# Performance work log

Hardware: AMD Instinct MI355X
Metric: run time of the kernel (lower is better)

## Reference

```python
"""One inference step of a hybrid diffusion / flow-matching backbone (4 interleaved layers).

Layer i uses token mixer (i mod 4): 0 differential attention, 1 bidirectional mLSTM,
2 2-D neighbourhood attention, 3 windowed GQA with sink logits. Every layer is followed by
a squared-ReLU MLP. Each sub-layer is wrapped in sandwich RMSNorm with adaLN shift/scale/gate
from SiLU(cond) @ w_mod[i] (cond = c for latents, learned c_ctx for context tokens).
Context tokens form an un-noised prefix that reads only context; latents read context + latents.

Inputs:
  x_prompt (BATCH, SEQ, D_MODEL)          context tokens of new requests (group i)
  x_sample (DEC_BATCH, DEC_SEQ, D_MODEL)  noisy latent grid tokens (group ii), row=t//64, col=t%64
  cache_a_k, cache_a_v (DEC_BATCH, N_LAYERS_A, PAST_LEN, A_HEADS, 2*A_HALF_DIM)
  state_b_C (DEC_BATCH, N_LAYERS_B, 2, B_HEADS, B_DV, B_DK)   final context mLSTM states (fwd, bwd)
  state_b_n (DEC_BATCH, N_LAYERS_B, 2, B_HEADS, B_DK)
  state_b_m (DEC_BATCH, N_LAYERS_B, 2, B_HEADS)
  cache_c_k, cache_c_v (DEC_BATCH, N_LAYERS_C, PAST_LEN, C_HEADS, C_HEAD_DIM)
  cache_d_k, cache_d_v (DEC_BATCH, N_LAYERS_D, PAST_LEN, D_KV_HEADS, D_HEAD_DIM)
  c (DEC_BATCH, D_MODEL) conditioning vectors; then weights (c_ctx first).
Returns (y_prompt, y_sample, new_a_k, new_a_v, new_b_C, new_b_n, new_b_m, new_c_k, new_c_v, new_d_k, new_d_v):
  y_prompt (BATCH, SEQ, D_MODEL), y_sample (DEC_BATCH, DEC_SEQ, D_MODEL),
  new_* = group (i) context tensors in the layout of the matching cache/state input with leading
  dim BATCH and context length SEQ.
"""
import math
import jax, jax.numpy as jnp
from jax import lax
import numpy as np

D_MODEL = 2048
BATCH = 16
SEQ = 256
DEPTH = 4
DEC_BATCH = 4
DEC_SEQ = 1024
PAST_LEN = 512

GRID_W = 64
N_MIXERS = 4
N_LAYERS_A = (DEPTH + N_MIXERS - 1) // N_MIXERS
N_LAYERS_B = (DEPTH + N_MIXERS - 2) // N_MIXERS
N_LAYERS_C = (DEPTH + N_MIXERS - 3) // N_MIXERS
N_LAYERS_D = (DEPTH + N_MIXERS - 4) // N_MIXERS
D_FF = 4 * D_MODEL
N_MOD = 6
RMS_EPS = 1e-6
ROPE_THETA = 10000.0
Q_BLOCK = 128

A_HEADS = 16
A_HALF_DIM = D_MODEL // A_HEADS // 2
A_V_DIM = 2 * A_HALF_DIM

B_HEADS = 8
B_DK = D_MODEL // 2 // B_HEADS
B_DV = D_MODEL // B_HEADS
B_CHUNK = 64
B_IN = 2 * B_HEADS * B_DK + 2 * B_HEADS * B_DV + 4 * B_HEADS

C_HEADS = 16
C_HEAD_DIM = D_MODEL // C_HEADS
NA_ROWS_MAX = 8
NA_COLS = 16
NA_QCOLS = 16
NA_KCOLS = 32

D_HEADS = 32
D_KV_HEADS = 8
D_GROUP = D_HEADS // D_KV_HEADS
D_HEAD_DIM = D_MODEL // D_HEADS
WINDOW = 128


def rmsnorm(x, g):
    xf = x.astype(jnp.float32)
    y = xf * lax.rsqrt(jnp.mean(xf * xf, axis=-1, keepdims=True) + RMS_EPS)
    return (y * g.astype(jnp.float32)).astype(x.dtype)


def adaln_in(x, g, shift, scale):
    return rmsnorm(x, g) * (1.0 + scale) + shift


def modulation(cvec, w, b):
    m = (jax.nn.silu(cvec) @ w + b)[:, None, :]
    return jnp.split(m, N_MOD, axis=-1)


def sqrelu_mlp(h, w1, w2):
    return jnp.square(jax.nn.relu(h @ w1)) @ w2


def rope_half(x, pos):
    half = x.shape[-1] // 2
    inv = ROPE_THETA ** (-jnp.arange(half, dtype=jnp.float32) / half)
    ang = pos.astype(jnp.float32)[:, None] * inv
    ang = ang.reshape((pos.shape[0],) + (1,) * (x.ndim - 3) + (half,))
    cos, sin = jnp.cos(ang).astype(x.dtype), jnp.sin(ang).astype(x.dtype)
    x1, x2 = x[..., :half], x[..., half:]
    return jnp.concatenate([x1 * cos - x2 * sin, x1 * sin + x2 * cos], axis=-1)


def axial_rope(x):
    t = jnp.arange(x.shape[1])
    d = x.shape[-1] // 2
    return jnp.concatenate([rope_half(x[..., :d], t // GRID_W), rope_half(x[..., d:], t % GRID_W)], axis=-1)


def map_query_blocks(fn, q):
    B, T = q.shape[:2]
    nb = T // Q_BLOCK
    qb = jnp.swapaxes(q.reshape((B, nb, Q_BLOCK) + q.shape[2:]), 0, 1)
    out = lax.map(fn, (qb, jnp.arange(nb)))
    return jnp.swapaxes(out, 0, 1).reshape((B, T) + out.shape[3:])


def softmax_attn_block(qb, k, v):
    s = jnp.einsum('bqhd,bkhd->bhqk', qb, k, preferred_element_type=jnp.float32) * (qb.shape[-1] ** -0.5)
    p = jax.nn.softmax(s, axis=-1)
    return jnp.einsum('bhqk,bkhd->bqhd', p.astype(v.dtype), v)


def diff_split(h, w_in):
    B, T, _ = h.shape
    q, k, v = jnp.split(h @ w_in, 3, axis=-1)
    return (q.reshape(B, T, A_HEADS, 2, A_HALF_DIM), k.reshape(B, T, A_HEADS, 2, A_HALF_DIM),
            v.reshape(B, T, A_HEADS, A_V_DIM))


def diff_lambda(lam_p, lam_init):
    lp = lam_p.astype(jnp.float32)
    return jnp.exp(jnp.sum(lp[0] * lp[1], -1)) - jnp.exp(jnp.sum(lp[2] * lp[3], -1)) + lam_init


def diff_core(qb, k, v, lam):
    s = jnp.einsum('bqhjd,bkhjd->bhjqk', qb, k, preferred_element_type=jnp.float32) * (A_HALF_DIM ** -0.5)
    p = jax.nn.softmax(s, axis=-1)
    a = p[:, :, 0] - lam[None, :, None, None] * p[:, :, 1]
    return jnp.einsum('bhqk,bkhd->bqhd', a.astype(v.dtype), v)


def diff_out(o, subln, lam_init, w_out):
    B, T = o.shape[:2]
    return (rmsnorm(o, subln) * (1.0 - lam_init)).reshape(B, T, -1) @ w_out


def diff_attn_context(h, w_in, w_out, lam_p, subln, lam_init):
    B, T, _ = h.shape
    q, k, v = diff_split(h, w_in)
    lam = diff_lambda(lam_p, lam_init)
    o = map_query_blocks(lambda a: diff_core(a[0], k, v, lam), q)
    return diff_out(o, subln, lam_init, w_out), k.reshape(B, T, A_HEADS, A_V_DIM), v


def diff_attn_latent(h, ck, cv, w_in, w_out, lam_p, subln, lam_init):
    B, T, _ = h.shape
    q, k, v = diff_split(h, w_in)
    q, k = axial_rope(q), axial_rope(k)
    kk = jnp.concatenate([ck.reshape(B, ck.shape[1], A_HEADS, 2, A_HALF_DIM).astype(k.dtype), k], axis=1)
    vv = jnp.concatenate([cv.astype(v.dtype), v], axis=1)
    lam = diff_lambda(lam_p, lam_init)
    o = map_query_blocks(lambda a: diff_core(a[0], kk, vv, lam), q)
    return diff_out(o, subln, lam_init, w_out)


def mlstm_chunked(q, k, v, ig, lf, C0, n0, m0):
    B, T = q.shape[:2]
    L = B_CHUNK
    nc = T // L

    def to_chunks(a):
        return jnp.swapaxes(a.reshape((B, nc, L) + a.shape[2:]), 0, 1)

    xs = (to_chunks(q), to_chunks(k), to_chunks(v), to_chunks(ig), to_chunks(lf))
    causal = jnp.tril(jnp.ones((L, L), dtype=bool))

    def step(carry, xc):
        C, n, m = carry
        qc, kc, vc, ic, fc = xc
        b = jnp.cumsum(fc, axis=1)
        dm = b[:, :, None, :] - b[:, None, :, :] + ic[:, None, :, :]
        dm = jnp.where(causal[None, :, :, None], dm, -jnp.inf)
        inter = b + m[:, None, :]
        m_t = jnp.maximum(inter, jnp.max(dm, axis=2))
        w = jnp.exp(dm - m_t[:, :, None, :])
        a_in = jnp.exp(inter - m_t)
        sw = jnp.einsum('bthd,bshd->btsh', qc, kc, preferred_element_type=jnp.float32) * w
        num = (jnp.einsum('btsh,bshv->bthv', sw, vc, preferred_element_type=jnp.float32)
               + a_in[..., None] * jnp.einsum('bhvd,bthd->bthv', C, qc, preferred_element_type=jnp.float32))
        den = jnp.sum(sw, axis=2) + a_in * jnp.einsum('bhd,bthd->bth', n, qc, preferred_element_type=jnp.float32)
        h = num / jnp.maximum(jnp.abs(den), jnp.exp(-m_t))[..., None]
        wl, al = w[:, -1], a_in[:, -1]
        C_new = al[..., None, None] * C + jnp.einsum('bsh,bshv,bshd->bhvd', wl, vc, kc, preferred_element_type=jnp.float32)
        n_new = al[..., None] * n + jnp.einsum('bsh,bshd->bhd', wl, kc, preferred_element_type=jnp.float32)
        return (C_new, n_new, m_t[:, -1]), h

    init = (C0.astype(jnp.float32), n0.astype(jnp.float32), m0.astype(jnp.float32))
    (C, n, m), hs = lax.scan(step, init, xs)
    hs = jnp.swapaxes(hs, 0, 1).reshape(B, T, B_HEADS, B_DV)
    return hs, C, n, m


def mlstm_proj(h, w_in, gate_bias):
    B, T, _ = h.shape
    qk, vd = B_HEADS * B_DK, B_HEADS * B_DV
    q, k, v, o, g = jnp.split(h @ w_in, [qk, 2 * qk, 2 * qk + vd, 2 * qk + 2 * vd], axis=-1)
    q = q.reshape(B, T, B_HEADS, B_DK) * (B_DK ** -0.5)
    k = k.reshape(B, T, B_HEADS, B_DK)
    v = v.reshape(B, T, B_HEADS, B_DV)
    g = g.astype(jnp.float32).reshape(B, T, 4, B_HEADS) + gate_bias.astype(jnp.float32)
    return q, k, v, o, g


def _rev(a, d):
    return a if d == 0 else jnp.flip(a, axis=1)


def mlstm_bidir(q, k, v, g, C0, n0, m0):
    hsum, Cs, ns, ms = 0.0, [], [], []
    for d in range(2):
        ig = g[:, :, 2 * d]
        lf = jax.nn.log_sigmoid(g[:, :, 2 * d + 1])
        hd, Cd, nd, md = mlstm_chunked(_rev(q, d), _rev(k, d), _rev(v, d), _rev(ig, d), _rev(lf, d),
                                       C0[:, d], n0[:, d], m0[:, d])
        hsum = hsum + _rev(hd, d)
        Cs.append(Cd); ns.append(nd); ms.append(md)
    return hsum, jnp.stack(Cs, axis=1), jnp.stack(ns, axis=1), jnp.stack(ms, axis=1)


def mlstm_out(hsum, o, norm_w, w_out):
    B, T = hsum.shape[:2]
    hn = rmsnorm(hsum.astype(o.dtype), norm_w.reshape(B_HEADS, B_DV))
    return (hn.reshape(B, T, -1) * jax.nn.sigmoid(o)) @ w_out


def mlstm_context(h, w_in, gate_bias, norm_w, w_out):
    B = h.shape[0]
    q, k, v, o, g = mlstm_proj(h, w_in, gate_bias)
    C0 = jnp.zeros((B, 2, B_HEADS, B_DV, B_DK), jnp.float32)
    n0 = jnp.zeros((B, 2, B_HEADS, B_DK), jnp.float32)
    m0 = jnp.zeros((B, 2, B_HEADS), jnp.float32)
    hsum, C, n, m = mlstm_bidir(q, k, v, g, C0, n0, m0)
    return mlstm_out(hsum, o, norm_w, w_out), C, n, m


def mlstm_latent(h, C0, n0, m0, w_in, gate_bias, norm_w, w_out):
    q, k, v, o, g = mlstm_proj(h, w_in, gate_bias)
    hsum, _, _, _ = mlstm_bidir(q, k, v, g, C0, n0, m0)
    return mlstm_out(hsum, o, norm_w, w_out)


def na_split(h, w_in):
    B, T, _ = h.shape
    q, k, v = jnp.split(h @ w_in, 3, axis=-1)
    return tuple(a.reshape(B, T, C_HEADS, C_HEAD_DIM) for a in (q, k, v))


def na_context(h, w_in, w_out):
    B, T, _ = h.shape
    q, k, v = na_split(h, w_in)
    o = map_query_blocks(lambda a: softmax_attn_block(a[0], k, v), q)
    return o.reshape(B, T, -1) @ w_out, k, v


def na_latent(h, ck, cv, w_in, w_out, rpb):
    B, T, _ = h.shape
    rows = T // GRID_W
    kh = min(NA_ROWS_MAX, rows)
    q, k, v = na_split(h, w_in)
    ck, cv = ck.astype(k.dtype), cv.astype(v.dtype)
    qg = q.reshape(B, rows, GRID_W, C_HEADS, C_HEAD_DIM)
    kg = k.reshape(B, rows, GRID_W, C_HEADS, C_HEAD_DIM)
    vg = v.reshape(B, rows, GRID_W, C_HEADS, C_HEAD_DIM)
    ncb = GRID_W // NA_QCOLS
    col0 = np.clip(np.arange(ncb) * NA_QCOLS - NA_COLS // 2, 0, GRID_W - NA_KCOLS)
    kcols = col0[:, None] + np.arange(NA_KCOLS)
    qcols = np.arange(ncb)[:, None] * NA_QCOLS + np.arange(NA_QCOLS)
    cstart = np.clip(qcols - NA_COLS // 2, 0, GRID_W - NA_COLS)
    col_ok = (kcols[:, None, :] >= cstart[..., None]) & (kcols[:, None, :] < cstart[..., None] + NA_COLS)
    dcol = np.clip(kcols[:, None, :] - qcols[..., None], -(NA_COLS - 1), NA_COLS - 1) + NA_COLS - 1
    bias_col = rpb.astype(jnp.float32)[:, :, dcol]
    n_nb = kh * NA_KCOLS
    scale = C_HEAD_DIM ** -0.5

    def row_fn(a):
        qr, r = a
        r0 = jnp.clip(r - kh // 2, 0, rows - kh)
        kr = lax.dynamic_slice_in_dim(kg, r0, kh, axis=1)[:, :, kcols]
        vr = lax.dynamic_slice_in_dim(vg, r0, kh, axis=1)[:, :, kcols]
        qb = qr.reshape(B, ncb, NA_QCOLS, C_HEADS, C_HEAD_DIM)
        s_nb = jnp.einsum('bjqhd,bijkhd->bhjqik', qb, kr, preferred_element_type=jnp.float32) * scale
        drow = r0 + jnp.arange(kh) - r + NA_ROWS_MAX - 1
        bias = jnp.transpose(jnp.take(bias_col, drow, axis=1), (0, 2, 3, 1, 4))
        s_nb = jnp.where(col_ok[:, :, None, :], s_nb + bias, -jnp.inf)
        s_ctx = jnp.einsum('bjqhd,bkhd->bhjqk', qb, ck, preferred_element_type=jnp.float32) * scale
        p = jax.nn.softmax(jnp.concatenate([s_nb.reshape(B, C_HEADS, ncb, NA_QCOLS, n_nb), s_ctx], axis=-1), axis=-1)
        p = p.astype(v.dtype)
        p_nb = p[..., :n_nb].reshape(B, C_HEADS, ncb, NA_QCOLS, kh, NA_KCOLS)
        o = (jnp.einsum('bhjqik,bijkhd->bjqhd', p_nb, vr)
             + jnp.einsum('bhjqk,bkhd->bjqhd', p[..., n_nb:], cv))
        return o.reshape(B, GRID_W, C_HEADS, C_HEAD_DIM)

    o = lax.map(row_fn, (jnp.swapaxes(qg, 0, 1), jnp.arange(rows)))
    return jnp.swapaxes(o, 0, 1).reshape(B, T, -1) @ w_out


def gqa_split(h, w_in):
    B, T, _ = h.shape
    q, k, v = jnp.split(h @ w_in, [D_HEADS * D_HEAD_DIM, (D_HEADS + D_KV_HEADS) * D_HEAD_DIM], axis=-1)
    return (q.reshape(B, T, D_KV_HEADS, D_GROUP, D_HEAD_DIM), k.reshape(B, T, D_KV_HEADS, D_HEAD_DIM),
            v.reshape(B, T, D_KV_HEADS, D_HEAD_DIM))


def sink_probs(s, sk):
    skb = sk[None, :, :, None, None]
    m = jnp.maximum(jnp.max(s, axis=-1, keepdims=True), skb)
    e = jnp.exp(s - m)
    return e / (jnp.sum(e, axis=-1, keepdims=True) + jnp.exp(skb - m))


def gqa_context(h, w_in, w_out, sink):
    B, T, _ = h.shape
    q, k, v = gqa_split(h, w_in)
    sk = sink.astype(jnp.float32).reshape(D_KV_HEADS, D_GROUP)

    def blk(a):
        s = jnp.einsum('bqhgd,bkhd->bhgqk', a[0], k, preferred_element_type=jnp.float32) * (D_HEAD_DIM ** -0.5)
        return jnp.einsum('bhgqk,bkhd->bqhgd', sink_probs(s, sk).astype(v.dtype), v)

    o = map_query_blocks(blk, q)
    return o.reshape(B, T, -1) @ w_out, k, v


def gqa_latent(h, ck, cv, w_in, w_out, sink):
    B, T, _ = h.shape
    q, k, v = gqa_split(h, w_in)
    q, k = axial_rope(q), axial_rope(k)
    ck, cv = ck.astype(k.dtype), cv.astype(v.dtype)
    pad = ((0, 0), (Q_BLOCK, Q_BLOCK), (0, 0), (0, 0))
    kp, vp = jnp.pad(k, pad), jnp.pad(v, pad)
    band = 3 * Q_BLOCK
    sk = sink.astype(jnp.float32).reshape(D_KV_HEADS, D_GROUP)
    scale = D_HEAD_DIM ** -0.5

    def blk(a):
        qb, bi = a
        kb = lax.dynamic_slice_in_dim(kp, bi * Q_BLOCK, band, axis=1)
        vb = lax.dynamic_slice_in_dim(vp, bi * Q_BLOCK, band, axis=1)
        qpos = bi * Q_BLOCK + jnp.arange(Q_BLOCK)
        kpos = (bi - 1) * Q_BLOCK + jnp.arange(band)
        valid = (kpos[None, :] >= 0) & (kpos[None, :] < T) & (jnp.abs(qpos[:, None] - kpos[None, :]) <= WINDOW)
        s_loc = jnp.einsum('bqhgd,bkhd->bhgqk', qb, kb, preferred_element_type=jnp.float32) * scale
        s_loc = jnp.where(valid, s_loc, -jnp.inf)
        s_ctx = jnp.einsum('bqhgd,bkhd->bhgqk', qb, ck, preferred_element_type=jnp.float32) * scale
        p = sink_probs(jnp.concatenate([s_loc, s_ctx], axis=-1), sk).astype(v.dtype)
        return (jnp.einsum('bhgqk,bkhd->bqhgd', p[..., :band], vb)
                + jnp.einsum('bhgqk,bkhd->bqhgd', p[..., band:], cv))

    o = map_query_blocks(blk, q)
    return o.reshape(B, T, -1) @ w_out


def setup_inputs(seed: int = 0) -> dict:
    key = jax.random.key(seed)
    ks = jax.random.split(key, 40)
    D = D_MODEL

    def nrm(i, shape, s=1.0):
        return s * jax.random.normal(ks[i], shape, jnp.float32)

    return {
        'x_prompt': nrm(0, (BATCH, SEQ, D)),
        'x_sample': nrm(1, (DEC_BATCH, DEC_SEQ, D)),
        'cache_a_k': nrm(2, (DEC_BATCH, N_LAYERS_A, PAST_LEN, A_HEADS, A_V_DIM)),
        'cache_a_v': nrm(3, (DEC_BATCH, N_LAYERS_A, PAST_LEN, A_HEADS, A_V_DIM)),
        'state_b_C': nrm(4, (DEC_BATCH, N_LAYERS_B, 2, B_HEADS, B_DV, B_DK)),
        'state_b_n': nrm(5, (DEC_BATCH, N_LAYERS_B, 2, B_HEADS, B_DK)),
        'state_b_m': nrm(6, (DEC_BATCH, N_LAYERS_B, 2, B_HEADS)),
        'cache_c_k': nrm(7, (DEC_BATCH, N_LAYERS_C, PAST_LEN, C_HEADS, C_HEAD_DIM)),
        'cache_c_v': nrm(8, (DEC_BATCH, N_LAYERS_C, PAST_LEN, C_HEADS, C_HEAD_DIM)),
        'cache_d_k': nrm(9, (DEC_BATCH, N_LAYERS_D, PAST_LEN, D_KV_HEADS, D_HEAD_DIM)),
        'cache_d_v': nrm(10, (DEC_BATCH, N_LAYERS_D, PAST_LEN, D_KV_HEADS, D_HEAD_DIM)),
        'c': nrm(11, (DEC_BATCH, D)),
        'c_ctx': nrm(12, (D,)),
        'w_mod': nrm(13, (DEPTH, D, N_MOD * D), 0.5 * D ** -0.5),
        'b_mod': nrm(14, (DEPTH, N_MOD * D), 0.01),
        'g_norm': 1.0 + nrm(15, (DEPTH, 4, D), 0.05),
        'w_ff1': nrm(16, (DEPTH, D, D_FF), D ** -0.5),
        'w_ff2': nrm(17, (DEPTH, D_FF, D), D_FF ** -0.5),
        'a_w_in': nrm(18, (N_LAYERS_A, D, 3 * A_HEADS * A_V_DIM), D ** -0.5),
        'a_w_out': nrm(19, (N_LAYERS_A, A_HEADS * A_V_DIM, D), (A_HEADS * A_V_DIM) ** -0.5),
        'a_lambda': nrm(20, (N_LAYERS_A, 4, A_HEADS, A_HALF_DIM), 0.1),
        'a_subln': 1.0 + nrm(21, (N_LAYERS_A, A_V_DIM), 0.05),
        'b_w_in': nrm(22, (N_LAYERS_B, D, B_IN), D ** -0.5),
        'b_gate_bias': nrm(23, (N_LAYERS_B, 4, B_HEADS), 0.1) + jnp.array([0.0, 3.0, 0.0, 3.0], jnp.float32)[None, :, None],
        'b_w_out': nrm(24, (N_LAYERS_B, B_HEADS * B_DV, D), (B_HEADS * B_DV) ** -0.5),
        'b_norm': 1.0 + nrm(25, (N_LAYERS_B, B_HEADS * B_DV), 0.05),
        'c_w_in': nrm(26, (N_LAYERS_C, D, 3 * C_HEADS * C_HEAD_DIM), D ** -0.5),
        'c_w_out': nrm(27, (N_LAYERS_C, C_HEADS * C_HEAD_DIM, D), (C_HEADS * C_HEAD_DIM) ** -0.5),
        'c_rpb': nrm(28, (N_LAYERS_C, C_HEADS, 2 * NA_ROWS_MAX - 1, 2 * NA_COLS - 1), 0.5),
        'd_w_in': nrm(29, (N_LAYERS_D, D, (D_HEADS + 2 * D_KV_HEADS) * D_HEAD_DIM), D ** -0.5),
        'd_w_out': nrm(30, (N_LAYERS_D, D_HEADS * D_HEAD_DIM, D), (D_HEADS * D_HEAD_DIM) ** -0.5),
        'd_sink': nrm(31, (N_LAYERS_D, D_HEADS)),
    }


def reference(x_prompt, x_sample, cache_a_k, cache_a_v, state_b_C, state_b_n, state_b_m,
              cache_c_k, cache_c_v, cache_d_k, cache_d_v, c, c_ctx, w_mod, b_mod, g_norm,
              w_ff1, w_ff2, a_w_in, a_w_out, a_lambda, a_subln, b_w_in, b_gate_bias, b_w_out,
              b_norm, c_w_in, c_w_out, c_rpb, d_w_in, d_w_out, d_sink):
    xp, xs = x_prompt, x_sample
    a_k, a_v, b_C, b_n, b_m, c_k, c_v, d_k, d_v = [], [], [], [], [], [], [], [], []
    for i in range(DEPTH):
        kind, j = i % N_MIXERS, i // N_MIXERS
        mod_p = modulation(c_ctx[None, :], w_mod[i], b_mod[i])
        mod_s = modulation(c, w_mod[i], b_mod[i])
        hp = adaln_in(xp, g_norm[i, 0], mod_p[0], mod_p[1])
        hs = adaln_in(xs, g_norm[i, 0], mod_s[0], mod_s[1])
        if kind == 0:
            lam_init = 0.8 - 0.6 * math.exp(-0.3 * i)
            yp, kc, vc = diff_attn_context(hp, a_w_in[j], a_w_out[j], a_lambda[j], a_subln[j], lam_init)
            ys = diff_attn_latent(hs, cache_a_k[:, j], cache_a_v[:, j], a_w_in[j], a_w_out[j],
                                  a_lambda[j], a_subln[j], lam_init)
            a_k.append(kc); a_v.append(vc)
        elif kind == 1:
            yp, Cc, nc_, mc = mlstm_context(hp, b_w_in[j], b_gate_bias[j], b_norm[j], b_w_out[j])
            ys = mlstm_latent(hs, state_b_C[:, j], state_b_n[:, j], state_b_m[:, j],
                              b_w_in[j], b_gate_bias[j], b_norm[j], b_w_out[j])
            b_C.append(Cc); b_n.append(nc_); b_m.append(mc)
        elif kind == 2:
            yp, kc, vc = na_context(hp, c_w_in[j], c_w_out[j])
            ys = na_latent(hs, cache_c_k[:, j], cache_c_v[:, j], c_w_in[j], c_w_out[j], c_rpb[j])
            c_k.append(kc); c_v.append(vc)
        else:
            yp, kc, vc = gqa_context(hp, d_w_in[j], d_w_out[j], d_sink[j])
            ys = gqa_latent(hs, cache_d_k[:, j], cache_d_v[:, j], d_w_in[j], d_w_out[j], d_sink[j])
            d_k.append(kc); d_v.append(vc)
        xp = xp + mod_p[2] * rmsnorm(yp, g_norm[i, 1])
        xs = xs + mod_s[2] * rmsnorm(ys, g_norm[i, 1])
        hp = adaln_in(xp, g_norm[i, 2], mod_p[3], mod_p[4])
        hs = adaln_in(xs, g_norm[i, 2], mod_s[3], mod_s[4])
        xp = xp + mod_p[5] * rmsnorm(sqrelu_mlp(hp, w_ff1[i], w_ff2[i]), g_norm[i, 3])
        xs = xs + mod_s[5] * rmsnorm(sqrelu_mlp(hs, w_ff1[i], w_ff2[i]), g_norm[i, 3])
    return (xp, xs, jnp.stack(a_k, axis=1), jnp.stack(a_v, axis=1), jnp.stack(b_C, axis=1),
            jnp.stack(b_n, axis=1), jnp.stack(b_m, axis=1), jnp.stack(c_k, axis=1),
            jnp.stack(c_v, axis=1), jnp.stack(d_k, axis=1), jnp.stack(d_v, axis=1))
```

## Files before the change

### kernel.hip

```cpp
#include <hip/hip_runtime.h>
#include <cstdio>
#include <cstdint>
#include <cmath>
namespace pg8 {
#define PG8_LAS __attribute__((address_space(3)))
typedef unsigned short bf16_t;
typedef short bf16x8 __attribute__((ext_vector_type(8)));
typedef float f32x4 __attribute__((ext_vector_type(4)));
typedef unsigned u32x4 __attribute__((ext_vector_type(4)));
constexpr int BM = 256, BK = 64, HALF = 128, HTB = HALF * BK * 2  , STAGE_BYTES = 8 * HTB, NXCD = 8, WGM = 8;

__host__ __device__ __forceinline__ int lds_byte(int r, int c) { const int st = (r >> 4) * 2 + (c >> 5), rr = r & 15, cc = c & 31, ob = rr * 64 + cc * 2; return st * 1024 + (ob ^ (((ob >> 9) & 1) << 5)); }
__host__ __device__ __forceinline__ void stage_rc(int b, int& R, int& C) { const int st = b / 1024, sb = b % 1024, swz = sb ^ (((sb >> 9) & 1) << 5); R = (st >> 1) * 16 + swz / 64; C = (st & 1) * 32 + (swz % 64) / 2; }
__host__ __device__ __forceinline__ int perm32(int rho) { const int n = rho >> 4, i = rho & 15; return 8 * (i >> 2) + 4 * n + (i & 3); }

struct Unit { int pm, pn; };
struct Gemm { const bf16_t* A; const bf16_t* Bt; int M, N, K; };

struct StaticOrder {
    int nM, nN, nwg, G, c;
    __host__ __device__ void init(int M, int N, int G_, int c_) { nM = M / BM; nN = N / BM; nwg = nM * nN; G = G_; c = c_; }
    __host__ __device__ bool next(int i, Unit& u) const {
        const long L = (long)i * G + c; if (L >= nwg) return false;
        int wgid = (int)L; { const int q = nwg / NXCD, r = nwg % NXCD, xcd = wgid % NXCD, off = wgid / NXCD; wgid = (xcd < r ? xcd * (q + 1) : r * (q + 1) + (xcd - r) * q) + off; }
        const int nig = WGM * nN, gid = wgid / nig, fm = gid * WGM, gsz = (nM - fm) < WGM ? (nM - fm) : WGM;
        u.pm = fm + ((wgid % nig) % gsz); u.pn = (wgid % nig) / gsz; return true;
    }
    __device__ __forceinline__ void a_ready(const Unit&) const {}
    __device__ __forceinline__ void done(const Unit&) const {}
};

__device__ __forceinline__ unsigned cvt_pk_bf16(float lo, float hi) { unsigned r; asm volatile("v_cvt_pk_bf16_f32 %0, %1, %2" : "=v"(r) : "v"(lo), "v"(hi)); return r; }
typedef float f32x2 __attribute__((ext_vector_type(2)));

struct EpiF32 {
    static constexpr bool PERM = false, AFTER_DRAIN = false;
    float* C; int ldc;
    __device__ __forceinline__ void operator()(const f32x4 (&acc)[2][2][4][2], const Unit& u, int wr, int wc, int fr, int fq) const {
        const int row0 = u.pm * BM + wr * 64 + fr, col0 = u.pn * BM + wc * 32 + 4 * fq;
#pragma unroll
        for (int ai = 0; ai < 2; ++ai)
#pragma unroll
            for (int m = 0; m < 4; ++m) { float* rowp = C + (size_t)(row0 + ai * HALF + m * 16) * ldc + col0;
#pragma unroll
                for (int bj = 0; bj < 2; ++bj)
#pragma unroll
                    for (int n = 0; n < 2; ++n) *(f32x4*)(rowp + bj * HALF + n * 16) = acc[ai][bj][m][n]; }
    }
};
struct EpiSqRelu {
    static constexpr bool PERM = true, AFTER_DRAIN = false;
    bf16_t* O; int ldc;
    __device__ __forceinline__ void operator()(const f32x4 (&acc)[2][2][4][2], const Unit& u, int wr, int wc, int fr, int fq) const {
        const int row0 = u.pm * BM + wr * 64 + fr, col0 = u.pn * BM + wc * 32 + 8 * fq;
#pragma unroll
        for (int ai = 0; ai < 2; ++ai)
#pragma unroll
            for (int m = 0; m < 4; ++m) { bf16_t* rowp = O + (size_t)(row0 + ai * HALF + m * 16) * ldc + col0;
#pragma unroll
                for (int bj = 0; bj < 2; ++bj) { f32x4 v0 = acc[ai][bj][m][0], v1 = acc[ai][bj][m][1];
#pragma unroll
                    for (int e = 0; e < 4; ++e) { const float a = fmaxf(v0[e], 0.f), b = fmaxf(v1[e], 0.f); v0[e] = a * a; v1[e] = b * b; }
                    u32x4 w; w.x = cvt_pk_bf16(v0[0], v0[1]); w.y = cvt_pk_bf16(v0[2], v0[3]); w.z = cvt_pk_bf16(v1[0], v1[1]); w.w = cvt_pk_bf16(v1[2], v1[3]);
                    *(u32x4*)(rowp + bj * HALF) = w; } }
    }
};
struct EpiInProj {
    static constexpr bool PERM = true, AFTER_DRAIN = false;
    bf16_t* O; int ldc;
    float* ck; float* cv;
    int kc0, vc0, kw;
    int rope_cols;
    const float* rtab;
    __device__ __forceinline__ void operator()(const f32x4 (&acc)[2][2][4][2], const Unit& u, int wr, int wc, int fr, int fq) const {
        const int row0 = u.pm * BM + wr * 64 + fr, colt = u.pn * BM, col0 = colt + wc * 32 + 8 * fq;
        float* cdst = nullptr; int ccol = 0;
        if (u.pm < 16 && ck != nullptr) {
            if (colt >= kc0 && colt < kc0 + kw) { cdst = ck; ccol = col0 - kc0; }
            else if (colt >= vc0 && colt < vc0 + kw) { cdst = cv; ccol = col0 - vc0; }
        }
        const bool rope = (u.pm >= 16) && (colt < rope_cols);
#pragma unroll
        for (int ai = 0; ai < 2; ++ai)
#pragma unroll
            for (int m = 0; m < 4; ++m) {
                const int row = row0 + ai * HALF + m * 16;
                bf16_t* rowp = O + (size_t)row * ldc + col0;
                int pos = 0; if (rope) { const int t = row & 1023; pos = (wc & 1) ? (t & 63) : (t >> 6); }
                const f32x4* tb = (const f32x4*)(rtab + (pos * 16 + 8 * (fq & 1)) * 2);
#pragma unroll
                for (int bj = 0; bj < 2; ++bj) { f32x4 v0 = acc[ai][bj][m][0], v1 = acc[ai][bj][m][1];
                    if (rope) {
                        const f32x4 t0 = tb[0], t1 = tb[1], t2 = tb[2], t3 = tb[3];
                        const float cs[8] = {t0[0], t0[2], t1[0], t1[2], t2[0], t2[2], t3[0], t3[2]};
                        const float sn[8] = {t0[1], t0[3], t1[1], t1[3], t2[1], t2[3], t3[1], t3[3]};
#pragma unroll
                        for (int e = 0; e < 4; ++e) {
                            const float a = v0[e], pa = __shfl_xor(a, 32), b = v1[e], pb = __shfl_xor(b, 32);
                            v0[e] = (fq < 2) ? a * cs[e] - pa * sn[e] : pa * sn[e] + a * cs[e];
                            v1[e] = (fq < 2) ? b * cs[4 + e] - pb * sn[4 + e] : pb * sn[4 + e] + b * cs[4 + e];
                        }
                    }
                    u32x4 w; w.x = cvt_pk_bf16(v0[0], v0[1]); w.y = cvt_pk_bf16(v0[2], v0[3]); w.z = cvt_pk_bf16(v1[0], v1[1]); w.w = cvt_pk_bf16(v1[2], v1[3]);
                    *(u32x4*)(rowp + bj * HALF) = w;
                    if (cdst) { float* cp = cdst + (size_t)row * kw + ccol + bj * HALF; *(f32x4*)cp = v0; *(f32x4*)(cp + 4) = v1; }
                } }
    }
};

template <class Epi, class Sched, bool ALIGN_EPI = false, bool SP2 = false>
__device__ __forceinline__ void gemm_phase(PG8_LAS unsigned char* lds, const Gemm g, const Sched& S, const Epi& E) {
    int tid_raw = threadIdx.x; asm volatile("" : "+v"(tid_raw));
    const int tid = tid_raw, wid = __builtin_amdgcn_readfirstlane(tid >> 6), lane = tid & 63, wr = wid >> 2, wc = wid & 3, fr = lane & 15, fq = lane >> 4;
    const int K = g.K, nt = K / BK;
    unsigned voffA[2], voffB[2];
#pragma unroll
    for (int i = 0; i < 2; ++i) { int R, C; stage_rc(tid * 16 + i * 8192, R, C); const int Rb = Epi::PERM ? ((R & ~31) + perm32(R & 31)) : R;
        voffA[i] = (unsigned)(R * K + C) * 2u; voffB[i] = (unsigned)(Rb * K + C) * 2u; }
    const size_t kstep = (size_t)(BK * 2);
    const size_t hstep = (size_t)HALF * K * 2;
    const size_t tstep = 2 * hstep;
    const unsigned ldsw = (unsigned)wid * 1024u;
    const int aoff = lds_byte(wr * 64 + fr, fq * 8), boff = lds_byte(wc * 32 + fr, fq * 8);
#define PG8_SA(b, h) (((b) * 2 + (h)) * HTB)
#define PG8_SB(b, h) ((4 + (b) * 2 + (h)) * HTB)
#define PG8_STAGE(bufoff, gbase, voff) do { _Pragma("unroll") for (int _i = 0; _i < 2; ++_i) \
        __builtin_amdgcn_global_load_lds((const unsigned*)((const char*)(gbase) + (voff)[_i]), (PG8_LAS unsigned*)(lds + (bufoff) + ldsw + _i * 8192), 16, 0, 0); } while (0)
#define PG8_LDA(dst, b, h) do { _Pragma("unroll") for (int m = 0; m < 4; ++m) _Pragma("unroll") for (int k = 0; k < 2; ++k) dst[m][k] = *(const PG8_LAS bf16x8*)(lds + PG8_SA(b, h) + aoff + m * 2048 + k * 1024); } while (0)
#define PG8_LDB(dst, b, h) do { _Pragma("unroll") for (int n = 0; n < 2; ++n) _Pragma("unroll") for (int k = 0; k < 2; ++k) dst[n][k] = *(const PG8_LAS bf16x8*)(lds + PG8_SB(b, h) + boff + n * 2048 + k * 1024); } while (0)
#define PG8_MMA(ai, bj, At, Bt) do { __builtin_amdgcn_s_setprio(1); _Pragma("unroll") for (int m = 0; m < 4; ++m) _Pragma("unroll") for (int n = 0; n < 2; ++n) _Pragma("unroll") for (int k = 0; k < 2; ++k) \
        acc[ai][bj][m][n] = __builtin_amdgcn_mfma_f32_16x16x32_bf16(Bt[n][k], At[m][k], acc[ai][bj][m][n], 0, 0, 0); __builtin_amdgcn_s_setprio(0); } while (0)
#define PG8_WAIT_V(n) asm volatile("s_waitcnt vmcnt(" #n ")" ::: "memory")
#define PG8_WAIT_L(n) asm volatile("s_waitcnt lgkmcnt(" #n ")" ::: "memory")
#define PG8_BAR __builtin_amdgcn_s_barrier()
#define PG8_SCHED __builtin_amdgcn_sched_barrier(0)
    Unit cur, nxt; int ui = 0;
    if (!S.next(0, cur)) return;
    f32x4 acc[2][2][4][2];
#pragma unroll
    for (int a = 0; a < 2; ++a)
#pragma unroll
        for (int b = 0; b < 2; ++b)
#pragma unroll
            for (int m = 0; m < 4; ++m)
#pragma unroll
                for (int n = 0; n < 2; ++n) acc[a][b][m][n] = (f32x4){0.f, 0.f, 0.f, 0.f};
    bf16x8 At[4][2], B0[2][2], B1[2][2];
    const char* cA = (const char*)g.A + (size_t)cur.pm * tstep; const char* cB = (const char*)g.Bt + (size_t)cur.pn * tstep;
    S.a_ready(cur);
    if constexpr (SP2) {
        PG8_STAGE(PG8_SB(0, 0), cB, voffB); PG8_STAGE(PG8_SB(0, 1), cB + hstep, voffB); PG8_STAGE(PG8_SA(0, 0), cA, voffA); PG8_STAGE(PG8_SA(0, 1), cA + hstep, voffA);
        if (wr == 1) PG8_BAR;
        PG8_WAIT_V(2); PG8_BAR;
        PG8_STAGE(PG8_SB(1, 0), cB + kstep, voffB); PG8_STAGE(PG8_SA(1, 0), cA + kstep, voffA); PG8_STAGE(PG8_SB(1, 1), cB + hstep + kstep, voffB);
        PG8_WAIT_V(6); PG8_BAR;
    } else {
        PG8_STAGE(PG8_SB(0, 0), cB, voffB); PG8_STAGE(PG8_SA(0, 0), cA, voffA); PG8_STAGE(PG8_SB(0, 1), cB + hstep, voffB); PG8_STAGE(PG8_SA(0, 1), cA + hstep, voffA);
        if (wr == 1) PG8_BAR;
        PG8_WAIT_V(4); PG8_BAR;
        PG8_STAGE(PG8_SB(1, 0), cB + kstep, voffB); PG8_STAGE(PG8_SA(1, 0), cA + kstep, voffA); PG8_STAGE(PG8_SB(1, 1), cB + hstep + kstep, voffB);
        PG8_WAIT_V(6); PG8_BAR;
    }
    for (;;) {
        const bool has_next = S.next(ui + 1, nxt);
        const char* nA = has_next ? (const char*)g.A + (size_t)nxt.pm * tstep : cA; const char* nB = has_next ? (const char*)g.Bt + (size_t)nxt.pn * tstep : cB;
        for (int t = 0; t < nt; t += 2) {
            const bool last = (t == nt - 2);
            const char* a1 = cA + (size_t)(t + 1) * kstep;
            const char* a2 = last ? nA : cA + (size_t)(t + 2) * kstep; const char* b2 = last ? nB : cB + (size_t)(t + 2) * kstep;
            const char* a3 = a2 + kstep; const char* b3 = b2 + kstep;
            if (last && has_next) S.a_ready(nxt);
            if constexpr (SP2) {
            PG8_LDB(B0, 0, 0); PG8_LDB(B1, 0, 1); PG8_SCHED; PG8_LDA(At, 0, 0); PG8_STAGE(PG8_SA(1, 1), a1 + hstep, voffA);
            PG8_WAIT_V(8); PG8_WAIT_L(0); PG8_BAR; PG8_MMA(0, 0, At, B0); PG8_MMA(0, 1, At, B1); PG8_BAR; PG8_SCHED;
            PG8_LDA(At, 0, 1); PG8_STAGE(PG8_SB(0, 0), b2, voffB); PG8_STAGE(PG8_SB(0, 1), b2 + hstep, voffB); PG8_STAGE(PG8_SA(0, 0), a2, voffA);
            PG8_WAIT_V(8); PG8_WAIT_L(0); PG8_BAR; PG8_MMA(1, 0, At, B0); PG8_MMA(1, 1, At, B1); PG8_BAR; PG8_SCHED;
            PG8_LDB(B0, 1, 0); PG8_LDB(B1, 1, 1); PG8_SCHED; PG8_LDA(At, 1, 0); PG8_STAGE(PG8_SA(0, 1), a2 + hstep, voffA);
            PG8_WAIT_V(8); PG8_WAIT_L(0); PG8_BAR; PG8_MMA(0, 0, At, B0); PG8_MMA(0, 1, At, B1); PG8_BAR; PG8_SCHED;
            PG8_LDA(At, 1, 1); PG8_STAGE(PG8_SB(1, 0), b3, voffB); PG8_STAGE(PG8_SB(1, 1), b3 + hstep, voffB); PG8_STAGE(PG8_SA(1, 0), a3, voffA);
            PG8_WAIT_V(8); PG8_WAIT_L(0); PG8_BAR; PG8_MMA(1, 0, At, B0); PG8_MMA(1, 1, At, B1); PG8_BAR; PG8_SCHED;
            } else {
            PG8_LDB(B0, 0, 0); PG8_SCHED; PG8_LDA(At, 0, 0); PG8_STAGE(PG8_SA(1, 1), a1 + hstep, voffA);
            PG8_WAIT_L(8); PG8_BAR; PG8_WAIT_L(0); PG8_MMA(0, 0, At, B0); PG8_BAR; PG8_SCHED;
            PG8_LDB(B1, 0, 1); PG8_STAGE(PG8_SB(0, 0), b2, voffB);
            PG8_BAR; PG8_WAIT_L(0); PG8_MMA(0, 1, At, B1); PG8_BAR;
            PG8_LDA(At, 0, 1); PG8_STAGE(PG8_SA(0, 0), a2, voffA);
            PG8_BAR; PG8_WAIT_L(0); PG8_MMA(1, 0, At, B0); PG8_BAR; PG8_SCHED;
            PG8_STAGE(PG8_SB(0, 1), b2 + hstep, voffB);
            PG8_WAIT_V(6); PG8_BAR; PG8_MMA(1, 1, At, B1); PG8_BAR;
            PG8_LDB(B0, 1, 0); PG8_SCHED; PG8_LDA(At, 1, 0); PG8_STAGE(PG8_SA(0, 1), a2 + hstep, voffA);
            PG8_WAIT_L(8); PG8_BAR; PG8_WAIT_L(0); PG8_MMA(0, 0, At, B0); PG8_BAR; PG8_SCHED;
            PG8_LDB(B1, 1, 1); PG8_STAGE(PG8_SB(1, 0), b3, voffB);
            PG8_BAR; PG8_WAIT_L(0); PG8_MMA(0, 1, At, B1); PG8_BAR;
            PG8_LDA(At, 1, 1); PG8_STAGE(PG8_SA(1, 0), a3, voffA);
            PG8_BAR; PG8_WAIT_L(0); PG8_MMA(1, 0, At, B0); PG8_BAR; PG8_SCHED;
            PG8_STAGE(PG8_SB(1, 1), b3 + hstep, voffB);
            PG8_WAIT_V(6); PG8_BAR; PG8_MMA(1, 1, At, B1); PG8_BAR;
            }
        }
        if constexpr (ALIGN_EPI) { if (wr == 0) PG8_BAR; }
        if constexpr (!Epi::AFTER_DRAIN) { E(acc, cur, wr, wc, fr, fq); S.done(cur); }
        if (!has_next) break;
#pragma unroll
        for (int a = 0; a < 2; ++a)
#pragma unroll
            for (int b = 0; b < 2; ++b)
#pragma unroll
                for (int m = 0; m < 4; ++m)
#pragma unroll
                    for (int n = 0; n < 2; ++n) acc[a][b][m][n] = (f32x4){0.f, 0.f, 0.f, 0.f};
        cur = nxt; cA = nA; cB = nB; ++ui;
        if constexpr (ALIGN_EPI) { if (wr == 1) PG8_BAR; }
    }
    PG8_WAIT_V(0);
    if constexpr (!ALIGN_EPI) { if (wr == 0) PG8_BAR; }
    PG8_BAR;
    if constexpr (Epi::AFTER_DRAIN) { E.fused(acc, cur, wr, wc, fr, fq, lds, wid, lane); S.done(cur); }
#undef PG8_SA
#undef PG8_SB
#undef PG8_STAGE
#undef PG8_LDA
#undef PG8_LDB
#undef PG8_MMA
#undef PG8_WAIT_V
#undef PG8_WAIT_L
#undef PG8_BAR
#undef PG8_SCHED
}
}

constexpr int NWAVES = 8, NTHR = 512;
constexpr int DM = 2048, NTOK = 8192, NCTX = 4096, DFF = 8192, NLAYER = 4, NMODC = 12288;
constexpr float RMS_EPS = 1e-6f;
constexpr float LOG2E = 1.4426950408889634f;

constexpr size_t MiB = 1u << 20;
constexpr size_t WS_CTL = 0, CTL_ZERO_BYTES = 1 * MiB;
constexpr size_t WS_ROPE = 1 * MiB;
constexpr size_t WS_MOD = 2 * MiB;
constexpr size_t WS_MODP = 4 * MiB;
constexpr size_t WS_GATES = 12 * MiB;
constexpr size_t WS_W = 16 * MiB;
constexpr size_t W_AIN = WS_W, W_AOUT = W_AIN + 24 * MiB, W_BIN = W_AOUT + 8 * MiB, W_BOUT = W_BIN + 24 * MiB;
constexpr size_t W_CIN = W_BOUT + 8 * MiB, W_COUT = W_CIN + 24 * MiB, W_DIN = W_COUT + 8 * MiB, W_DOUT = W_DIN + 12 * MiB;
constexpr size_t W_FF1 = W_DOUT + 8 * MiB, W_FF2 = W_FF1 + 128 * MiB;
constexpr size_t WS_H = W_FF2 + 128 * MiB;
constexpr size_t WS_QKV = WS_H + 32 * MiB;
constexpr size_t WS_O = WS_QKV + 96 * MiB;
constexpr size_t WS_Y = WS_O + 32 * MiB;
constexpr size_t WS_U = WS_Y + 64 * MiB;
constexpr size_t WS_CAK = WS_U + 128 * MiB, WS_CAV = WS_CAK + 8 * MiB, WS_CCK = WS_CAV + 8 * MiB, WS_CCV = WS_CCK + 8 * MiB;
constexpr size_t WS_CDK = WS_CCV + 8 * MiB, WS_CDV = WS_CDK + 2 * MiB, WS_SC = WS_CDV + 2 * MiB;
constexpr size_t WS_END = WS_SC + 4 * MiB;
constexpr int CW_BAR = 4096;

constexpr size_t O_YP = 0, O_AK = 16777216, O_AV = 25165824, O_BC = 33554432, O_BN = 41943040, O_BM = 41975808, O_CK = 41976064, O_CV = 50364672, O_DK = 58753280, O_DV = 60850432, O_END = 62947584;

constexpr int LDS_PHASE_BYTES = 155648;
constexpr int MISC_OFF = LDS_PHASE_BYTES;
constexpr int LDS_BYTES = LDS_PHASE_BYTES + 256;

#define LAS __attribute__((address_space(3)))
#define DI __device__ __forceinline__
typedef unsigned short bf16;
typedef short bf16x8 __attribute__((ext_vector_type(8)));
typedef short s16x4 __attribute__((ext_vector_type(4)));
typedef float f32x16 __attribute__((ext_vector_type(16)));
typedef float f32x4 __attribute__((ext_vector_type(4)));
typedef float f32x2 __attribute__((ext_vector_type(2)));
typedef unsigned u32x4 __attribute__((ext_vector_type(4)));
typedef unsigned u32x2 __attribute__((ext_vector_type(2)));
typedef __bf16 bf16x2_t __attribute__((ext_vector_type(2)));
typedef LAS char* ldsp;

DI unsigned pk2(float lo, float hi) { f32x2 v = {lo, hi}; bf16x2_t b = __builtin_convertvector(v, bf16x2_t); return __builtin_bit_cast(unsigned, b); }
DI float bf2f(unsigned short v) { return __uint_as_float(((unsigned)v) << 16); }
DI float bflo(unsigned w) { return __uint_as_float(w << 16); }
DI float bfhi(unsigned w) { return __uint_as_float(w & 0xffff0000u); }
DI float ex2(float x) { return __builtin_amdgcn_exp2f(x); }
DI float wave_sum(float v) {
#pragma unroll
    for (int o = 1; o < 64; o <<= 1) v += __shfl_xor(v, o);
    return v;
}
DI float hmax(float x) { auto rr = __builtin_amdgcn_permlane32_swap(__float_as_uint(x), __float_as_uint(x), false, false); return fmaxf(__uint_as_float(rr[0]), __uint_as_float(rr[1])); }
DI float hsum(float x) { auto rr = __builtin_amdgcn_permlane32_swap(__float_as_uint(x), __float_as_uint(x), false, false); return __uint_as_float(rr[0]) + __uint_as_float(rr[1]); }
DI int crow(int r, int hi) { return (r & 3) + 8 * (r >> 2) + 4 * hi; }

#define XB_TMO      128
#define XB_XCNT(j)  (256  + 64 * (j))
#define XB_XSUB(j)  (1280 + 64 * (j))
#define XB_XGEN(j)  (2304 + 64 * (j))
#define XB_TOP      3328
#define XB_TOPGEN   3392
#define XCD_BAR_WORDS 3456
#define XB_SPIN_CAP (1u << 18)
__device__ __forceinline__ unsigned xb_ld(unsigned* p)              { return __hip_atomic_load(p, __ATOMIC_RELAXED, __HIP_MEMORY_SCOPE_AGENT); }
__device__ __forceinline__ unsigned xb_add(unsigned* p, unsigned v) { return __hip_atomic_fetch_add(p, v, __ATOMIC_RELAXED, __HIP_MEMORY_SCOPE_AGENT); }
__device__ __forceinline__ unsigned xb_xcc_id() { return (unsigned)__builtin_amdgcn_s_getreg((3 << 11) | 20) & 0xFu; }
#define XB_SPIN(cond, bar) do { unsigned _sp = 0; while (cond) { __builtin_amdgcn_s_sleep(1); \
    if ((++_sp & 255u) == 0u) { if (xb_ld(&(bar)[XB_TMO])) break; if (_sp > XB_SPIN_CAP) { atomicAdd(&(bar)[XB_TMO], 1u); break; } } } } while (0)
struct XcdBarrier { unsigned* bar; unsigned x; volatile LAS unsigned* st; };
__device__ __forceinline__ XcdBarrier xcd_barrier_post(unsigned* bar, volatile LAS unsigned* st) {
    XcdBarrier b; b.bar = bar; b.x = xb_xcc_id(); b.st = st;
    if (threadIdx.x == 0) (void)xb_add(&bar[XB_XCNT(b.x)], 1u);
    return b;
}
__device__ __forceinline__ void xcd_barrier_complete(unsigned* bar, unsigned x, unsigned& nloc, unsigned& nx) {
    const unsigned G = gridDim.x * gridDim.y * gridDim.z;
    unsigned sum, cnt, mine, sp = 0u;
    for (;;) {
        sum = 0u; cnt = 0u; mine = 0u;
#pragma unroll
        for (unsigned j = 0; j < 16; ++j) { const unsigned c = xb_ld(&bar[XB_XCNT(j)]); sum += c; cnt += (c > 0u) ? 1u : 0u; mine = (j == x) ? c : mine; }
        if (sum == G) break;
        __builtin_amdgcn_s_sleep(1);
        if ((++sp & 255u) == 0u) { if (xb_ld(&bar[XB_TMO])) break; if (sp > XB_SPIN_CAP) { atomicAdd(&bar[XB_TMO], 1u); break; } }
    }
    nloc = mine > 0u ? mine : 1u; nx = cnt > 0u ? cnt : 1u;
}
__device__ __forceinline__ void xcd_barrier(const XcdBarrier& b) {
    asm volatile("s_waitcnt vmcnt(0)" ::: "memory");
    __syncthreads();
    if (threadIdx.x == 0) {
        unsigned* bar = b.bar;
        __builtin_amdgcn_s_waitcnt(0);
        unsigned nloc = b.st[0], nx = b.st[1];
        if (nloc == 0u) { xcd_barrier_complete(bar, b.x, nloc, nx); b.st[0] = nloc; b.st[1] = nx; }
        const unsigned old = xb_add(&bar[XB_XSUB(b.x)], 1u);
        const unsigned gen = old / nloc;
        if (old + 1u == (gen + 1u) * nloc) {
            __builtin_amdgcn_fence(__ATOMIC_RELEASE, "agent");
            asm volatile("s_waitcnt vmcnt(0)" ::: "memory");
            const unsigned og = xb_add(&bar[XB_TOP], 1u);
            const unsigned tg = og / nx;
            if (og + 1u == (tg + 1u) * nx) xb_add(&bar[XB_TOPGEN], 1u);
            else XB_SPIN(xb_ld(&bar[XB_TOPGEN]) == tg, bar);
            __builtin_amdgcn_fence(__ATOMIC_ACQUIRE, "agent");
            xb_add(&bar[XB_XGEN(b.x)], 1u);
            asm volatile("s_waitcnt vmcnt(0)" ::: "memory");
        } else {
            XB_SPIN(xb_ld(&bar[XB_XGEN(b.x)]) == gen, bar);
            __builtin_amdgcn_fence(__ATOMIC_ACQUIRE, "agent");
            asm volatile("s_waitcnt vmcnt(0)" ::: "memory");
        }
    }
    __syncthreads();
}

struct Args { const float* in[32]; float* out; unsigned char* ws; int ph_lo, ph_hi; };

DI void transpose_item(const float* W, int K, int N, int ld, bf16* WT, LAS float* scr, int item, int lane) {
    const int nblk = N / 32, kb = item / nblk, nb = item % nblk, k0 = 64 * kb, n0 = 32 * nb;
#pragma unroll 8
    for (int i = 0; i < 32; ++i) { const int kk = 2 * i + (lane >> 5); scr[kk * 33 + (lane & 31)] = W[(size_t)(k0 + kk) * ld + n0 + (lane & 31)]; }
    asm volatile("s_waitcnt lgkmcnt(0)" ::: "memory");
    const int c = lane & 7;
#pragma unroll
    for (int j = 0; j < 4; ++j) { const int n = (lane >> 3) + 8 * j; const LAS float* s = scr + (8 * c) * 33 + n;
        u32x4 o; o.x = pk2(s[0 * 33], s[1 * 33]); o.y = pk2(s[2 * 33], s[3 * 33]); o.z = pk2(s[4 * 33], s[5 * 33]); o.w = pk2(s[6 * 33], s[7 * 33]);
        *(u32x4*)(WT + (size_t)(n0 + n) * K + k0 + 8 * c) = o; }
    asm volatile("s_waitcnt lgkmcnt(0)" ::: "memory");
}
DI void cvt_flat(const float* src, bf16* dst, size_t n8, size_t gtid, size_t nthr) {
    for (size_t i = gtid; i < n8; i += nthr) { const f32x4 a = *(const f32x4*)(src + i * 8), b = *(const f32x4*)(src + i * 8 + 4);
        u32x4 o; o.x = pk2(a[0], a[1]); o.y = pk2(a[2], a[3]); o.z = pk2(b[0], b[1]); o.w = pk2(b[2], b[3]); *(u32x4*)(dst + i * 8) = o; }
}
DI float silu(float x) { return x / (1.f + __expf(-x)); }

DI void p0a_prologue(const Args& A, ldsp lds, int G, int bid, int tid) {
    const int lane = tid & 63, wave = tid >> 6;
    unsigned char* ws = A.ws;
    const int gw = bid * NWAVES + wave, NGW = G * NWAVES;
    LAS float* scr = (LAS float*)(lds + wave * 16384);
    constexpr int I_IN = (DM / 64) * (6144 / 32), I_OUT = (DM / 64) * (DM / 32), I_DIN = (DM / 64) * (3072 / 32), I_F1 = (DM / 64) * (DFF / 32), I_F2 = (DFF / 64) * (DM / 32);
    constexpr int NITEMS = 3 * I_IN + 4 * I_OUT + I_DIN + 4 * I_F1 + 4 * I_F2;
    for (int it = gw; it < NITEMS; it += NGW) {
        int r = it;
        if (r < I_IN) { transpose_item(A.in[18], DM, 6144, 6144, (bf16*)(ws + W_AIN), scr, r, lane); continue; } r -= I_IN;
        if (r < I_OUT) { transpose_item(A.in[19], DM, DM, DM, (bf16*)(ws + W_AOUT), scr, r, lane); continue; } r -= I_OUT;
        if (r < I_IN) { transpose_item(A.in[22], DM, 6144, 6176, (bf16*)(ws + W_BIN), scr, r, lane); continue; } r -= I_IN;
        if (r < I_OUT) { transpose_item(A.in[24], DM, DM, DM, (bf16*)(ws + W_BOUT), scr, r, lane); continue; } r -= I_OUT;
        if (r < I_IN) { transpose_item(A.in[26], DM, 6144, 6144, (bf16*)(ws + W_CIN), scr, r, lane); continue; } r -= I_IN;
        if (r < I_OUT) { transpose_item(A.in[27], DM, DM, DM, (bf16*)(ws + W_COUT), scr, r, lane); continue; } r -= I_OUT;
        if (r < I_DIN) { transpose_item(A.in[29], DM, 3072, 3072, (bf16*)(ws + W_DIN), scr, r, lane); continue; } r -= I_DIN;
        if (r < I_OUT) { transpose_item(A.in[30], DM, DM, DM, (bf16*)(ws + W_DOUT), scr, r, lane); continue; } r -= I_OUT;
        if (r < 4 * I_F1) { const int L = r / I_F1; r -= L * I_F1;
            transpose_item(A.in[16] + (size_t)L * DM * DFF, DM, DFF, DFF, (bf16*)(ws + W_FF1) + (size_t)L * DM * DFF, scr, r, lane); continue; } r -= 4 * I_F1;
        { const int L = r / I_F2; r -= L * I_F2;
            transpose_item(A.in[17] + (size_t)L * DM * DFF, DFF, DM, DM, (bf16*)(ws + W_FF2) + (size_t)L * DM * DFF, scr, r, lane); }
    }
    const size_t gtid = (size_t)bid * NTHR + tid, nthr = (size_t)G * NTHR;
    cvt_flat(A.in[2], (bf16*)(ws + WS_CAK), (size_t)4 * 512 * 2048 / 8, gtid, nthr);
    cvt_flat(A.in[3], (bf16*)(ws + WS_CAV), (size_t)4 * 512 * 2048 / 8, gtid, nthr);
    cvt_flat(A.in[7], (bf16*)(ws + WS_CCK), (size_t)4 * 512 * 2048 / 8, gtid, nthr);
    cvt_flat(A.in[8], (bf16*)(ws + WS_CCV), (size_t)4 * 512 * 2048 / 8, gtid, nthr);
    cvt_flat(A.in[9], (bf16*)(ws + WS_CDK), (size_t)4 * 512 * 512 / 8, gtid, nthr);
    cvt_flat(A.in[10], (bf16*)(ws + WS_CDV), (size_t)4 * 512 * 512 / 8, gtid, nthr);
    cvt_flat(A.in[4], (bf16*)(ws + WS_SC), (size_t)4 * 2 * 8 * 256 * 128 / 8, gtid, nthr);
    if (gtid < 1024) {
        const int pos = (int)gtid >> 4, i = (int)gtid & 15;
        double inv = 1.0; for (int k = 0; k < i; ++k) inv *= 0.5623413251903491;
        const double rev = (double)pos * inv * 0.15915494309189535;
        const double fr = rev - floor(rev);
        float* rt = (float*)(ws + WS_ROPE);
        rt[gtid * 2] = __builtin_amdgcn_cosf((float)fr); rt[gtid * 2 + 1] = __builtin_amdgcn_sinf((float)fr);
    }
    float* modp = (float*)(ws + WS_MODP);
    for (int un = gw; un < 4 * 48 * 8; un += NGW) {
        const int L = un / 384, rem = un % 384, cb = rem >> 3, ks = rem & 7;
        const float* wm = A.in[13] + ((size_t)L * DM + ks * 256) * NMODC + cb * 256 + lane * 4;
        f32x4 acc[5];
#pragma unroll
        for (int c = 0; c < 5; ++c) acc[c] = (f32x4){0.f, 0.f, 0.f, 0.f};
#pragma unroll 4
        for (int k = 0; k < 256; ++k) {
            const f32x4 w = *(const f32x4*)(wm + (size_t)k * NMODC);
            const int kk = ks * 256 + k;
            const float s0 = silu(A.in[12][kk]);
            acc[0] += w * s0;
#pragma unroll
            for (int c = 1; c < 5; ++c) { const float s = silu(A.in[11][(c - 1) * DM + kk]); acc[c] += w * s; }
        }
#pragma unroll
        for (int c = 0; c < 5; ++c) *(f32x4*)(modp + ((size_t)(L * 8 + ks) * 5 + c) * NMODC + cb * 256 + lane * 4) = acc[c];
    }
}
DI void p0b_modreduce(const Args& A, int G, int bid, int tid) {
    const float* modp = (const float*)(A.ws + WS_MODP); float* mod = (float*)(A.ws + WS_MOD);
    for (int i = bid * NTHR + tid; i < 4 * 5 * NMODC; i += G * NTHR) {
        const int L = i / (5 * NMODC), rem = i % (5 * NMODC), c = rem / NMODC, col = rem % NMODC;
        float s = A.in[14][L * NMODC + col];
#pragma unroll
        for (int ks = 0; ks < 8; ++ks) s += modp[((size_t)(L * 8 + ks) * 5 + c) * NMODC + col];
        mod[i] = s;
    }
}

struct RowP {
    const float* Y;
    int mod_gate;
    int Lg;
    int gpost;
    int has_next;
    int Ln;
    int gpre;
    int mod_shift;
    int do_gates;
};
DI void row_phase(const Args& A, const RowP& P, ldsp lds, int G, int bid, int tid) {
    const int lane = tid & 63, wave = tid >> 6;
    const int gw = bid * NWAVES + wave, NGW = G * NWAVES;
    float* X = A.out; bf16* H = (bf16*)(A.ws + WS_H);
    const float* mod = (const float*)(A.ws + WS_MOD); const float* gn = A.in[15];
    for (int r = gw; r < NTOK; r += NGW) {
        const int cond = r < NCTX ? 0 : 1 + ((r - NCTX) >> 10);
        f32x4 x[8];
        if (P.Y == nullptr) {
            const float* src = r < NCTX ? A.in[0] + (size_t)r * DM : A.in[1] + (size_t)(r - NCTX) * DM;
#pragma unroll
            for (int j = 0; j < 8; ++j) x[j] = *(const f32x4*)(src + 4 * lane + 256 * j);
        } else {
            f32x4 y[8]; float ss = 0.f;
#pragma unroll
            for (int j = 0; j < 8; ++j) { y[j] = *(const f32x4*)(P.Y + (size_t)r * DM + 4 * lane + 256 * j); ss += (y[j][0] * y[j][0] + y[j][1] * y[j][1]) + (y[j][2] * y[j][2] + y[j][3] * y[j][3]); }
            const float rs = 1.0f / sqrtf(wave_sum(ss) * (1.f / DM) + RMS_EPS);
            const float* gate = mod + ((size_t)(P.Lg * 5 + cond) * 6 + P.mod_gate) * DM; const float* gp = gn + (size_t)P.gpost * DM;
#pragma unroll
            for (int j = 0; j < 8; ++j) { const f32x4 xv = *(const f32x4*)(X + (size_t)r * DM + 4 * lane + 256 * j);
                const f32x4 gt = *(const f32x4*)(gate + 4 * lane + 256 * j), gg = *(const f32x4*)(gp + 4 * lane + 256 * j);
                x[j] = xv + gt * (y[j] * rs * gg); }
        }
#pragma unroll
        for (int j = 0; j < 8; ++j) *(f32x4*)(X + (size_t)r * DM + 4 * lane + 256 * j) = x[j];
        if (P.has_next) {
            float ss = 0.f;
#pragma unroll
            for (int j = 0; j < 8; ++j) ss += (x[j][0] * x[j][0] + x[j][1] * x[j][1]) + (x[j][2] * x[j][2] + x[j][3] * x[j][3]);
            const float rs = 1.0f / sqrtf(wave_sum(ss) * (1.f / DM) + RMS_EPS);
            const float* sh = mod + ((size_t)(P.Ln * 5 + cond) * 6 + P.mod_shift) * DM; const float* sc = sh + DM; const float* gp = gn + (size_t)P.gpre * DM;
#pragma unroll
            for (int j = 0; j < 8; ++j) { const f32x4 gg = *(const f32x4*)(gp + 4 * lane + 256 * j), s1 = *(const f32x4*)(sc + 4 * lane + 256 * j), s0 = *(const f32x4*)(sh + 4 * lane + 256 * j);
                x[j] = (x[j] * rs * gg) * (1.0f + s1) + s0;
                u32x2 o; o.x = pk2(x[j][0], x[j][1]); o.y = pk2(x[j][2], x[j][3]);
                *(u32x2*)(H + (size_t)r * DM + 4 * lane + 256 * j) = o; }
            if (P.do_gates) {
                LAS float* hrow = (LAS float*)(lds + wave * 8192);
#pragma unroll
                for (int j = 0; j < 8; ++j) *(LAS f32x4*)(hrow + 4 * lane + 256 * j) = x[j];
                asm volatile("s_waitcnt lgkmcnt(0)" ::: "memory");
                const float* Wg = A.in[22] + 6144;
                float acc[32];
#pragma unroll
                for (int g = 0; g < 32; ++g) acc[g] = 0.f;
#pragma unroll 2
                for (int i = 0; i < 32; ++i) { const int c = lane + 64 * i; const float hv = hrow[c]; const float* wr = Wg + (size_t)c * 6176;
#pragma unroll
                    for (int q = 0; q < 8; ++q) { const f32x4 w = *(const f32x4*)(wr + 4 * q);
                        acc[4 * q] += hv * w[0]; acc[4 * q + 1] += hv * w[1]; acc[4 * q + 2] += hv * w[2]; acc[4 * q + 3] += hv * w[3]; } }
                float mine = 0.f;
#pragma unroll
                for (int g = 0; g < 32; ++g) { const float sg = wave_sum(acc[g]); mine = (lane == g) ? sg : mine; }
                if (lane < 32) ((float*)(A.ws + WS_GATES))[(size_t)r * 32 + lane] = mine + A.in[23][lane];
                asm volatile("s_waitcnt lgkmcnt(0)" ::: "memory");
            }
        }
    }
}

typedef short v4i16_t __attribute__((ext_vector_type(4)));
DI s16x4 tr_read(ldsp p) { return __builtin_bit_cast(s16x4, __builtin_amdgcn_ds_read_tr16_b64_v4i16((LAS v4i16_t*)p)); }
#define MFMA32(a, b, c) __builtin_amdgcn_mfma_f32_32x32x16_bf16((a), (b), (c), 0, 0, 0)

template <int NS> DI void qk_tile(f32x16& s, ldsp kaddr, const bf16x8 (&qr)[NS]) {
#pragma unroll
    for (int i = 0; i < 16; ++i) s[i] = 0.f;
#pragma unroll
    for (int d0 = 0; d0 < NS; ++d0) { const bf16x8 a = *(const LAS bf16x8*)(kaddr + 32 * d0); s = MFMA32(a, qr[d0], s); }
}
template <int NS> DI void qk_tile_lq(f32x16& s, ldsp kaddr, ldsp qaddr) {
#pragma unroll
    for (int i = 0; i < 16; ++i) s[i] = 0.f;
#pragma unroll
    for (int d0 = 0; d0 < NS; ++d0) { const bf16x8 a = *(const LAS bf16x8*)(kaddr + 32 * d0); const bf16x8 b = *(const LAS bf16x8*)(qaddr + 32 * d0); s = MFMA32(a, b, s); }
}
template <int S> DI bf16x8 pack8(const f32x16& p) {
    u32x4 w; w.x = pk2(p[8 * S + 0], p[8 * S + 1]); w.y = pk2(p[8 * S + 2], p[8 * S + 3]); w.z = pk2(p[8 * S + 4], p[8 * S + 5]); w.w = pk2(p[8 * S + 6], p[8 * S + 7]);
    return __builtin_bit_cast(bf16x8, w);
}
template <int ND> DI void pv_tile(f32x16 (&o)[ND], ldsp vaddr, int pvb, bf16x8 p0, bf16x8 p1) {
#pragma unroll
    for (int d0 = 0; d0 < ND; ++d0) {
        const s16x4 l0 = tr_read(vaddr + 64 * d0), h0 = tr_read(vaddr + 8 * pvb + 64 * d0);
        const s16x4 l1 = tr_read(vaddr + 16 * pvb + 64 * d0), h1 = tr_read(vaddr + 24 * pvb + 64 * d0);
        const bf16x8 a0 = {l0[0], l0[1], l0[2], l0[3], h0[0], h0[1], h0[2], h0[3]};
        const bf16x8 a1 = {l1[0], l1[1], l1[2], l1[3], h1[0], h1[1], h1[2], h1[3]};
        o[d0] = MFMA32(a0, p0, o[d0]);
        o[d0] = MFMA32(a1, p1, o[d0]);
    }
}
template <int NC> DI void stage_ld(bf16x8 (&r)[NC / 64], const bf16* src, size_t gs, int tid) {
#pragma unroll
    for (int i = 0; i < NC / 64; ++i) { const int idx = tid + NTHR * i, row = idx / (NC / 8), c8 = idx % (NC / 8); r[i] = *(const bf16x8*)(src + (size_t)row * gs + c8 * 8); }
}
template <int NC> DI void stage_st(const bf16x8 (&r)[NC / 64], ldsp dst, int pb, int tid) {
#pragma unroll
    for (int i = 0; i < NC / 64; ++i) { const int idx = tid + NTHR * i, row = idx / (NC / 8), c8 = idx % (NC / 8); *(LAS bf16x8*)(dst + row * pb + c8 * 16) = r[i]; }
}

template <int DQK, int KW, int DV, bool QLDS, class Pol>
DI void attn_loop(ldsp lds, const Pol& P, const bf16x8 (&qr)[QLDS ? 1 : DQK / 16], ldsp qa, f32x16 (&o)[DV / 32], float& m, float& l, int tid) {
    constexpr int PKB = KW * 2 + 16, PVB = DV * 2 + 16, KBYTES = 64 * PKB, VBYTES = 64 * PVB, BUF = KBYTES + VBYTES;
    const int lane = tid & 63, r32 = lane & 31, h2 = lane >> 5, i16 = lane & 15, tq = i16 >> 2, tp = i16 & 3, blk = (lane >> 4) & 1;
    const int koff = r32 * PKB + P.kcol * 2 + h2 * 16;
    const int voff = (4 * h2 + tq) * PVB + (16 * blk + 4 * tp) * 2;
    bf16x8 kst[KW / 64], vst[DV / 64];
    const int n = P.nchunks;
    { const bf16 *kp, *vp; size_t st; P.src(0, kp, vp, st); stage_ld<KW>(kst, kp, st, tid); stage_ld<DV>(vst, vp, st, tid); }
    for (int c = 0; c < n; ++c) {
        ldsp kb = lds + (c & 1) * BUF; ldsp vb = kb + KBYTES;
        stage_st<KW>(kst, kb, PKB, tid); stage_st<DV>(vst, vb, PVB, tid);
        __syncthreads();
        if (c + 1 < n) { const bf16 *kp, *vp; size_t st; P.src(c + 1, kp, vp, st); stage_ld<KW>(kst, kp, st, tid); stage_ld<DV>(vst, vp, st, tid); }
        if (P.active(c)) {
#pragma unroll
            for (int kt = 0; kt < 2; ++kt) {
                f32x16 s0;
                if constexpr (QLDS) qk_tile_lq<DQK / 16>(s0, kb + koff + 32 * kt * PKB, qa); else qk_tile<DQK / 16>(s0, kb + koff + 32 * kt * PKB, qr);
                P.fix(c, kt, s0);
                float mx = s0[0];
#pragma unroll
                for (int r = 1; r < 16; ++r) mx = fmaxf(mx, s0[r]);
                mx = hmax(mx);
                const float mn = fmaxf(m, mx), alpha = ex2(m - mn); m = mn;
                float ps = 0.f;
#pragma unroll
                for (int r = 0; r < 16; ++r) { s0[r] = ex2(s0[r] - mn); ps += s0[r]; }
                ps = hsum(ps);
                l = l * alpha + ps;
#pragma unroll
                for (int d0 = 0; d0 < DV / 32; ++d0)
#pragma unroll
                    for (int r = 0; r < 16; ++r) o[d0][r] *= alpha;
                pv_tile<DV / 32>(o, vb + voff + 32 * kt * PVB, PVB, pack8<0>(s0), pack8<1>(s0));
            }
        }
    }
    __syncthreads();
}
template <int ND> DI void store_ot(const f32x16 (&o)[ND], float inv, bf16* orow, int h2) {
#pragma unroll
    for (int d0 = 0; d0 < ND; ++d0)
#pragma unroll
        for (int g = 0; g < 4; ++g) { u32x2 w; w.x = pk2(o[d0][4 * g] * inv, o[d0][4 * g + 1] * inv); w.y = pk2(o[d0][4 * g + 2] * inv, o[d0][4 * g + 3] * inv);
            *(u32x2*)(orow + 32 * d0 + 8 * g + 4 * h2) = w; }
}

struct PolA {
    int nchunks, kcol; const bf16* QKV; const bf16* CK; const bf16* CV; int b, h, latent;
    DI void src(int c, const bf16*& kp, const bf16*& vp, size_t& st) const {
        if (latent && c < 8) { const size_t off = ((size_t)(b * 512 + 64 * c) * 16 + h) * 128; kp = CK + off; vp = CV + off; st = 2048; }
        else { const int row = latent ? NCTX + b * 1024 + 64 * (c - 8) : b * 256 + 64 * c; kp = QKV + (size_t)row * 6144 + 2048 + h * 128; vp = kp + 2048; st = 6144; }
    }
    DI bool active(int) const { return true; }
    DI void fix(int, int, f32x16& s) const {
#pragma unroll
        for (int r = 0; r < 16; ++r) s[r] *= 0.125f * LOG2E;
    }
};
DI void phaseA(const Args& A, ldsp lds, int G, int bid, int tid) {
    const int lane = tid & 63, wave = tid >> 6, r32 = lane & 31, h2 = lane >> 5, j = wave >> 2, wq = wave & 3;
    const bf16* QKV = (const bf16*)(A.ws + WS_QKV); bf16* O = (bf16*)(A.ws + WS_O);
    const float lam_init = 0.2f;
    LAS float* xb = (LAS float*)lds;
    for (int u = bid; u < 1024; u += G) {
        PolA P; P.QKV = QKV; P.CK = (const bf16*)(A.ws + WS_CAK); P.CV = (const bf16*)(A.ws + WS_CAV); P.kcol = 64 * j;
        int rowbase;
        if (u < 512) { P.latent = 0; P.b = u >> 5; P.h = (u >> 1) & 15; P.nchunks = 4; rowbase = P.b * 256 + (u & 1) * 128; }
        else { const int v = u - 512; P.latent = 1; P.b = v >> 7; P.h = (v >> 3) & 15; P.nchunks = 24; rowbase = NCTX + P.b * 1024 + (v & 7) * 128; }
        const int row = rowbase + 32 * wq + r32;
        bf16x8 qr[4];
#pragma unroll
        for (int d0 = 0; d0 < 4; ++d0) qr[d0] = *(const bf16x8*)(QKV + (size_t)row * 6144 + P.h * 128 + j * 64 + 16 * d0 + 8 * h2);
        f32x16 o[4];
#pragma unroll
        for (int d0 = 0; d0 < 4; ++d0)
#pragma unroll
            for (int r = 0; r < 16; ++r) o[d0][r] = 0.f;
        float m = -1e30f, l = 0.f;
        attn_loop<64, 128, 128, false, PolA>(lds, P, qr, lds, o, m, l, tid);
        const float inv = 1.0f / l;
        if (j == 1) {
#pragma unroll
            for (int d0 = 0; d0 < 4; ++d0)
#pragma unroll
                for (int r = 0; r < 16; ++r) xb[((wq * 4 + d0) * 16 + r) * 64 + lane] = o[d0][r] * inv;
        }
        __syncthreads();
        if (j == 0) {
            const float* lp = A.in[20];
            float d1 = 0.f, d2 = 0.f;
#pragma unroll 8
            for (int d = 0; d < 64; ++d) { d1 += lp[(0 * 16 + P.h) * 64 + d] * lp[(1 * 16 + P.h) * 64 + d]; d2 += lp[(2 * 16 + P.h) * 64 + d] * lp[(3 * 16 + P.h) * 64 + d]; }
            const float lam = __expf(d1) - __expf(d2) + lam_init;
            float ss = 0.f;
#pragma unroll
            for (int d0 = 0; d0 < 4; ++d0)
#pragma unroll
                for (int r = 0; r < 16; ++r) { const float v = o[d0][r] * inv - lam * xb[((wq * 4 + d0) * 16 + r) * 64 + lane]; o[d0][r] = v; ss += v * v; }
            ss = hsum(ss);
            const float rs = (1.0f / sqrtf(ss * (1.f / 128.f) + RMS_EPS)) * (1.0f - lam_init);
            const float* sub = A.in[21];
#pragma unroll
            for (int d0 = 0; d0 < 4; ++d0)
#pragma unroll
                for (int r = 0; r < 16; ++r) o[d0][r] *= sub[32 * d0 + crow(r, h2)];
            store_ot<4>(o, rs, O + (size_t)row * DM + P.h * 128, h2);
        }
        __syncthreads();
    }
}

struct PolC {
    int nchunks, kcol; const bf16* QKV; const bf16* CK; const bf16* CV; int b, h, latent;
    int nb, krlo, r, r0, qc, cstart; const LAS float* rpb;
    DI void src(int c, const bf16*& kp, const bf16*& vp, size_t& st) const {
        if (latent && c >= nb) { const size_t off = ((size_t)(b * 512 + 64 * (c - nb)) * 16 + h) * 128; kp = CK + off; vp = CV + off; st = 2048; }
        else { const int row = latent ? NCTX + b * 1024 + 64 * (krlo + c) : b * 256 + 64 * c; kp = QKV + (size_t)row * 6144 + 2048 + h * 128; vp = kp + 2048; st = 6144; }
    }
    DI bool active(int c) const { return !latent || c >= nb || (krlo + c >= r0 && krlo + c < r0 + 8); }
    DI void fix(int c, int kt, f32x16& s) const {
        const float sc = 0.08838834764831845f;
        if (latent && c < nb) {
            int h2 = (threadIdx.x >> 5) & 1; asm volatile("" : "+v"(h2));
            const int kr = krlo + c;
            int drow = kr - r + 7; drow = drow < 0 ? 0 : (drow > 14 ? 14 : drow);
#pragma unroll
            for (int rr = 0; rr < 16; ++rr) { const int kc = 32 * kt + crow(rr, h2); const bool ok = (kc >= cstart) && (kc < cstart + 16);
                int dc = kc - qc + 15; dc = dc < 0 ? 0 : (dc > 30 ? 30 : dc);
                const float bias = rpb[drow * 31 + dc];
                s[rr] = ok ? (s[rr] * sc + bias) * LOG2E : -INFINITY; }
        } else {
#pragma unroll
            for (int rr = 0; rr < 16; ++rr) s[rr] *= sc * LOG2E;
        }
    }
};
DI void phaseC(const Args& A, ldsp lds, int G, int bid, int tid) {
    const int lane = tid & 63, wave = __builtin_amdgcn_readfirstlane(tid >> 6), r32 = lane & 31, h2 = lane >> 5;
    const bf16* QKV = (const bf16*)(A.ws + WS_QKV); bf16* O = (bf16*)(A.ws + WS_O);
    LAS float* rpbL = (LAS float*)(lds + 2 * (64 * 272 + 64 * 272));
    const ldsp qt = lds + 2 * (64 * 272 + 64 * 272) + 2048;
    for (int u = bid; u < 512; u += G) {
        PolC P; P.QKV = QKV; P.CK = (const bf16*)(A.ws + WS_CCK); P.CV = (const bf16*)(A.ws + WS_CCV); P.kcol = 0; P.rpb = rpbL;
        int row;
        if (u < 256) { P.latent = 0; P.b = u >> 4; P.h = u & 15; P.nchunks = 4; row = P.b * 256 + 32 * wave + r32; P.nb = 0; P.krlo = 0; P.r = 0; P.r0 = 0; P.qc = 0; P.cstart = 0; }
        else { const int v = u - 256; P.latent = 1; P.b = v >> 6; P.h = (v >> 2) & 15; const int R4 = v & 3;
            const int rlo = 4 * R4, rhi = 4 * R4 + 3;
            const int r0lo = rlo - 4 < 0 ? 0 : (rlo - 4 > 8 ? 8 : rlo - 4), r0hi = rhi - 4 < 0 ? 0 : (rhi - 4 > 8 ? 8 : rhi - 4);
            P.krlo = r0lo; P.nb = r0hi + 8 - r0lo; P.nchunks = P.nb + 8;
            P.r = rlo + (wave >> 1); P.r0 = P.r - 4 < 0 ? 0 : (P.r - 4 > 8 ? 8 : P.r - 4);
            P.qc = 32 * (wave & 1) + r32; P.cstart = P.qc - 8 < 0 ? 0 : (P.qc - 8 > 48 ? 48 : P.qc - 8);
            row = NCTX + P.b * 1024 + P.r * 64 + P.qc;
            for (int i = tid; i < 15 * 31; i += NTHR) rpbL[i] = A.in[28][(size_t)P.h * 465 + i];
        }
        { const bf16* qsrc = QKV + (size_t)(row - 32 * wave - r32) * 6144 + P.h * 128;
#pragma unroll
          for (int hh = 0; hh < 4; ++hh) { bf16x8 qs[2]; stage_ld<128>(qs, qsrc + (size_t)64 * hh * 6144, 6144, tid); stage_st<128>(qs, qt + 64 * hh * 272, 272, tid); } }
        const ldsp qa = qt + (32 * wave + r32) * 272 + h2 * 16;
        bf16x8 qr[1];
        f32x16 o[4];
#pragma unroll
        for (int d0 = 0; d0 < 4; ++d0)
#pragma unroll
            for (int r = 0; r < 16; ++r) o[d0][r] = 0.f;
        float m = -1e30f, l = 0.f;
        attn_loop<128, 128, 128, true, PolC>(lds, P, qr, qa, o, m, l, tid);
        store_ot<4>(o, 1.0f / l, O + (size_t)row * DM + P.h * 128, h2);
    }
}

struct PolD {
    int nchunks, kcol; const bf16* QKV; const bf16* CK; const bf16* CV; int b, kvh, latent;
    int nl, kc0, qpos;
    DI void src(int c, const bf16*& kp, const bf16*& vp, size_t& st) const {
        if (latent && c >= nl) { const size_t off = ((size_t)(b * 512 + 64 * (c - nl)) * 8 + kvh) * 64; kp = CK + off; vp = CV + off; st = 512; }
        else { const int row = latent ? NCTX + b * 1024 + 64 * (kc0 + c) : b * 256 + 64 * c; kp = QKV + (size_t)row * 3072 + 2048 + kvh * 64; vp = kp + 512; st = 3072; }
    }
    DI bool active(int) const { return true; }
    DI void fix(int c, int kt, f32x16& s) const {
        if (latent && c < nl) {
            int h2 = (threadIdx.x >> 5) & 1; asm volatile("" : "+v"(h2));
#pragma unroll
            for (int rr = 0; rr < 16; ++rr) { const int kpos = 64 * (kc0 + c) + 32 * kt + crow(rr, h2); const int d = qpos - kpos;
                s[rr] = (d <= 128 && d >= -128) ? s[rr] * (0.125f * LOG2E) : -INFINITY; }
        } else {
#pragma unroll
            for (int rr = 0; rr < 16; ++rr) s[rr] *= 0.125f * LOG2E;
        }
    }
};
DI void phaseD(const Args& A, ldsp lds, int G, int bid, int tid) {
    const int lane = tid & 63, wave = tid >> 6, r32 = lane & 31, h2 = lane >> 5, g = wave >> 1, qsub = wave & 1;
    const bf16* QKV = (const bf16*)(A.ws + WS_QKV); bf16* O = (bf16*)(A.ws + WS_O);
    for (int u = bid; u < 1024; u += G) {
        PolD P; P.QKV = QKV; P.CK = (const bf16*)(A.ws + WS_CDK); P.CV = (const bf16*)(A.ws + WS_CDV); P.kcol = 0;
        int row;
        if (u < 512) { P.latent = 0; P.b = u >> 5; P.kvh = (u >> 2) & 7; P.nchunks = 4; P.nl = 0; P.kc0 = 0; P.qpos = 0; row = P.b * 256 + 64 * (u & 3) + 32 * qsub + r32; }
        else { const int v = u - 512; P.latent = 1; P.b = v >> 7; P.kvh = (v >> 4) & 7; const int qb = v & 15;
            P.kc0 = qb - 2 < 0 ? 0 : qb - 2; const int kc1 = qb + 3 > 15 ? 15 : qb + 3; P.nl = kc1 - P.kc0 + 1; P.nchunks = P.nl + 8;
            P.qpos = 64 * qb + 32 * qsub + r32; row = NCTX + P.b * 1024 + P.qpos; }
        bf16x8 qr[4];
#pragma unroll
        for (int d0 = 0; d0 < 4; ++d0) qr[d0] = *(const bf16x8*)(QKV + (size_t)row * 3072 + P.kvh * 256 + g * 64 + 16 * d0 + 8 * h2);
        f32x16 o[2];
#pragma unroll
        for (int d0 = 0; d0 < 2; ++d0)
#pragma unroll
            for (int r = 0; r < 16; ++r) o[d0][r] = 0.f;
        float m = A.in[31][P.kvh * 4 + g] * LOG2E, l = 1.0f;
        attn_loop<64, 64, 64, false, PolD>(lds, P, qr, lds, o, m, l, tid);
        store_ot<2>(o, 1.0f / l, O + (size_t)row * DM + P.kvh * 256 + g * 64, h2);
    }
}

DI float logsigmoid(float x) { return fminf(x, 0.f) - log1pf(expf(-fabsf(x))); }
DI void mlstm_scan(const float* gates, int rowbase, int h, int dir, float m0, int T, LAS float* At, LAS float* Mt, LAS float* Gt, int lane) {
    float cG = 0.f, cM = m0;
#pragma unroll 1
    for (int seg = 0; seg < T; seg += 256) {
        float gi[4], gf[4];
#pragma unroll
        for (int e = 0; e < 4; ++e) { const int p = seg + lane * 4 + e, t = dir ? T - 1 - p : p; const float* gr = gates + (size_t)(rowbase + t) * 32 + dir * 16 + h;
            gi[e] = gr[0]; gf[e] = logsigmoid(gr[8]); }
        float run = 0.f;
#pragma unroll
        for (int e = 0; e < 4; ++e) { run += gf[e]; gf[e] = run; }
        float pre = run;
#pragma unroll
        for (int o = 1; o < 64; o <<= 1) { const float v = __shfl_up(pre, o); if (lane >= o) pre += v; }
        const float tot = __shfl(pre, 63);
        pre = pre - run + cG;
        float mx = -INFINITY;
#pragma unroll
        for (int e = 0; e < 4; ++e) { gf[e] += pre; gi[e] -= gf[e]; mx = fmaxf(mx, gi[e]); }
        float pm = mx;
#pragma unroll
        for (int o = 1; o < 64; o <<= 1) { const float v = __shfl_up(pm, o); if (lane >= o) pm = fmaxf(pm, v); }
        const float allm = __shfl(pm, 63);
        float ex = __shfl_up(pm, 1); if (lane == 0) ex = -INFINITY;
        float rm = fmaxf(cM, ex);
#pragma unroll
        for (int e = 0; e < 4; ++e) { const int p = seg + lane * 4 + e, t = dir ? T - 1 - p : p; rm = fmaxf(rm, gi[e]); At[t] = gi[e]; Mt[t] = rm; Gt[t] = gf[e]; }
        cG += tot; cM = fmaxf(cM, allm);
    }
}

constexpr int B_PKB = 272, B_PVB = 528, B_KBYTES = 64 * B_PKB, B_VBYTES = 64 * B_PVB, B_BUF = B_KBYTES + B_VBYTES;
constexpr int B_TAB = 2 * B_BUF;
DI void phaseB(const Args& A, ldsp lds, int G, int bid, int tid) {
    const int lane = tid & 63, wave = __builtin_amdgcn_readfirstlane(tid >> 6), r32 = lane & 31, h2 = lane >> 5, i16 = lane & 15, tq = i16 >> 2, tp = i16 & 3, blk = (lane >> 4) & 1;
    const int qsub = wave & 1, dvh = (wave >> 1) & 1, dir = wave >> 2;
    const bf16* QKV = (const bf16*)(A.ws + WS_QKV); bf16* O = (bf16*)(A.ws + WS_O); const float* gates = (const float*)(A.ws + WS_GATES);
    LAS float* At = (LAS float*)(lds + B_TAB); LAS float* Mt = At + 2048; LAS float* Gt = Mt + 2048; LAS float* sx = Gt + 2048;
    ldsp qt = lds + B_TAB + 24576 + 2048;
    LAS float* xb = (LAS float*)lds;
    const float scale = 0.08838834764831845f;
    for (int u = bid; u < 1024; u += G) {
        int latent, b, h, qb, T, rowbase;
        if (u < 512) { latent = 0; b = u >> 5; h = (u >> 2) & 7; qb = u & 3; T = 256; rowbase = b * 256; }
        else { const int v = u - 512; latent = 1; b = v >> 7; h = (v >> 4) & 7; qb = v & 15; T = 1024; rowbase = NCTX + b * 1024; }
        const int nch = T / 64;
        if (wave < 2) {
            const float m0 = latent ? A.in[6][(b * 2 + wave) * 8 + h] : 0.f;
            mlstm_scan(gates, rowbase, h, wave, m0, T, At + wave * 1024, Mt + wave * 1024, Gt + wave * 1024, lane);
        }
        __syncthreads();
        const int t = 64 * qb + 32 * qsub + r32, row = rowbase + t;
        const float Mq = Mt[dir * 1024 + t], Gq = Gt[dir * 1024 + t];
        { bf16x8 qs[2]; stage_ld<128>(qs, QKV + (size_t)(rowbase + 64 * qb) * 6144 + h * 128, 6144, tid); stage_st<128>(qs, qt, B_PKB, tid); }
        const ldsp qa = qt + (32 * qsub + r32) * B_PKB + h2 * 16;
        f32x16 o[4];
#pragma unroll
        for (int d0 = 0; d0 < 4; ++d0)
#pragma unroll
            for (int r = 0; r < 16; ++r) o[d0][r] = 0.f;
        float den = 0.f;
        const int koff = r32 * B_PKB + h2 * 16;
        const int voff = (4 * h2 + tq) * B_PVB + (16 * blk + 4 * tp) * 2 + dvh * 256;
        bf16x8 kst[2], vst[4];
        { const bf16* kp = QKV + (size_t)rowbase * 6144 + 1024 + h * 128; const bf16* vp = QKV + (size_t)rowbase * 6144 + 2048 + h * 256;
          stage_ld<128>(kst, kp, 6144, tid); stage_ld<256>(vst, vp, 6144, tid); }
        for (int c = 0; c < nch; ++c) {
            ldsp kb = lds + (c & 1) * B_BUF; ldsp vb = kb + B_KBYTES;
            stage_st<128>(kst, kb, B_PKB, tid); stage_st<256>(vst, vb, B_PVB, tid);
            __syncthreads();
            if (c + 1 < nch) { const bf16* kp = QKV + (size_t)(rowbase + 64 * (c + 1)) * 6144 + 1024 + h * 128; const bf16* vp = QKV + (size_t)(rowbase + 64 * (c + 1)) * 6144 + 2048 + h * 256;
                stage_ld<128>(kst, kp, 6144, tid); stage_ld<256>(vst, vp, 6144, tid); }
            const bool act = dir ? (c >= qb) : (c <= qb);
            if (act) {
#pragma unroll
                for (int kt = 0; kt < 2; ++kt) {
                    const bool tact = !(c == qb && (dir ? kt < qsub : kt > qsub));
                    if (tact) {
                        f32x16 s; qk_tile_lq<8>(s, kb + koff + 32 * kt * B_PKB, qa);
                        const bool diag = (c == qb); int h2l = h2; asm volatile("" : "+v"(h2l));
#pragma unroll
                        for (int r = 0; r < 16; ++r) { const int si = 64 * c + 32 * kt + crow(r, h2l);
                            const float w = ex2((At[dir * 1024 + si] - Mq) * LOG2E);
                            const bool ok = !diag || (dir ? si >= t : si <= t);
                            const float p = ok ? s[r] * scale * w : 0.f; s[r] = p; den += p; }
                        pv_tile<4>(o, vb + voff + 32 * kt * B_PVB, B_PVB, pack8<0>(s), pack8<1>(s));
                    }
                }
            }
        }
        den = hsum(den);
#ifndef NO_BSTATE
        if (latent) {
            const float m0 = A.in[6][(b * 2 + dir) * 8 + h];
            const float coef = ex2((m0 - Mq) * LOG2E) * scale;
            const bf16* SC = (const bf16*)(A.ws + WS_SC) + ((size_t)((b * 2 + dir) * 8 + h) * 256 + dvh * 128 + r32) * 128 + 8 * h2;
#pragma unroll
            for (int d0 = 0; d0 < 4; ++d0) { f32x16 tmp;
#pragma unroll
                for (int r = 0; r < 16; ++r) tmp[r] = 0.f;
#pragma unroll
                for (int ds = 0; ds < 8; ++ds) { const bf16x8 a = *(const bf16x8*)(SC + (size_t)d0 * 32 * 128 + 16 * ds); const bf16x8 qf = *(const LAS bf16x8*)(qa + 32 * ds); tmp = MFMA32(a, qf, tmp); }
#pragma unroll
                for (int r = 0; r < 16; ++r) o[d0][r] += coef * tmp[r]; }
            const float* n0 = A.in[5] + ((b * 2 + dir) * 8 + h) * 128 + 8 * h2;
            float dot = 0.f;
#pragma unroll
            for (int ds = 0; ds < 8; ++ds) { const bf16x8 qf = *(const LAS bf16x8*)(qa + 32 * ds);
#pragma unroll
                for (int jj = 0; jj < 8; ++jj) dot += bf2f((unsigned short)qf[jj]) * n0[16 * ds + jj]; }
            dot = hsum(dot);
            den += coef * dot;
        }
#endif
        const float hinv = 1.0f / fmaxf(fabsf(den), __expf(-(Gq + Mq)));
        __syncthreads();
        if (dir == 1) {
#pragma unroll
            for (int d0 = 0; d0 < 4; ++d0)
#pragma unroll
                for (int r = 0; r < 16; ++r) xb[(((wave & 3) * 4 + d0) * 16 + r) * 64 + lane] = o[d0][r] * hinv;
        }
        __syncthreads();
        float ss = 0.f;
        if (dir == 0) {
#pragma unroll
            for (int d0 = 0; d0 < 4; ++d0)
#pragma unroll
                for (int r = 0; r < 16; ++r) { const float v = o[d0][r] * hinv + xb[((wave * 4 + d0) * 16 + r) * 64 + lane]; o[d0][r] = v; ss += v * v; }
            ss = hsum(ss);
            if (h2 == 0) sx[wave * 32 + r32] = ss;
        }
        __syncthreads();
        if (dir == 0) {
            const float tot = ss + sx[(wave ^ 2) * 32 + r32];
            const float rs = 1.0f / sqrtf(tot * (1.f / 256.f) + RMS_EPS);
            const float* nw = A.in[25] + h * 256 + dvh * 128; const bf16* og = QKV + (size_t)row * 6144 + 4096 + h * 256 + dvh * 128;
#pragma unroll
            for (int d0 = 0; d0 < 4; ++d0)
#pragma unroll
                for (int g = 0; g < 4; ++g) { const int dv = 32 * d0 + 8 * g + 4 * h2;
                    const u32x2 ow = *(const u32x2*)(og + dv); const f32x4 nv = *(const f32x4*)(nw + dv);
                    const float g0 = 1.f / (1.f + __expf(-bflo(ow.x))), g1 = 1.f / (1.f + __expf(-bfhi(ow.x))), g2 = 1.f / (1.f + __expf(-bflo(ow.y))), g3 = 1.f / (1.f + __expf(-bfhi(ow.y)));
                    u32x2 w; w.x = pk2(o[d0][4 * g] * rs * nv[0] * g0, o[d0][4 * g + 1] * rs * nv[1] * g1); w.y = pk2(o[d0][4 * g + 2] * rs * nv[2] * g2, o[d0][4 * g + 3] * rs * nv[3] * g3);
                    *(u32x2*)(O + (size_t)row * DM + h * 256 + dvh * 128 + dv) = w; }
        }
        __syncthreads();
    }
    LAS float* Wt = sx + 256;
#ifndef NO_BFINAL
    for (int u = bid; u < 256; u += G) {
        const int b = u >> 4, h = (u >> 1) & 7, sd = u & 1, rowbase = b * 256;
        if (wave == 0) mlstm_scan(gates, rowbase, h, sd, 0.f, 256, At, Mt, Gt, lane);
        __syncthreads();
        const int tl = sd ? 0 : 255;
        const float MT = Mt[tl], GT = Gt[tl];
        if (tid < 256) Wt[tid] = ex2((At[tid] - MT) * LOG2E);
        __syncthreads();
        f32x16 acc[4];
#pragma unroll
        for (int nt = 0; nt < 4; ++nt)
#pragma unroll
            for (int r = 0; r < 16; ++r) acc[nt][r] = 0.f;
        float nacc = 0.f;
        const int aoff = (8 * h2 + tq) * B_PVB + (32 * wave + 16 * blk + 4 * tp) * 2;
        const int boff = (8 * h2 + tq) * B_PKB + (16 * blk + 4 * tp) * 2;
        bf16x8 kst[2], vst[4];
        { const bf16* kp = QKV + (size_t)rowbase * 6144 + 1024 + h * 128; const bf16* vp = QKV + (size_t)rowbase * 6144 + 2048 + h * 256;
          stage_ld<128>(kst, kp, 6144, tid); stage_ld<256>(vst, vp, 6144, tid); }
        for (int c = 0; c < 4; ++c) {
            ldsp kb = lds + (c & 1) * B_BUF; ldsp vb = kb + B_KBYTES;
#pragma unroll
            for (int i = 0; i < 4; ++i) { const int idx = tid + NTHR * i, rw = idx / 32; const float w = Wt[64 * c + rw];
                const u32x4 x = __builtin_bit_cast(u32x4, vst[i]); u32x4 y;
                y.x = pk2(bflo(x.x) * w, bfhi(x.x) * w); y.y = pk2(bflo(x.y) * w, bfhi(x.y) * w); y.z = pk2(bflo(x.z) * w, bfhi(x.z) * w); y.w = pk2(bflo(x.w) * w, bfhi(x.w) * w);
                vst[i] = __builtin_bit_cast(bf16x8, y); }
            stage_st<128>(kst, kb, B_PKB, tid); stage_st<256>(vst, vb, B_PVB, tid);
            __syncthreads();
            if (c + 1 < 4) { const bf16* kp = QKV + (size_t)(rowbase + 64 * (c + 1)) * 6144 + 1024 + h * 128; const bf16* vp = QKV + (size_t)(rowbase + 64 * (c + 1)) * 6144 + 2048 + h * 256;
                stage_ld<128>(kst, kp, 6144, tid); stage_ld<256>(vst, vp, 6144, tid); }
#pragma unroll
            for (int ks = 0; ks < 4; ++ks) {
                const s16x4 al = tr_read(vb + aoff + 16 * ks * B_PVB), ah = tr_read(vb + aoff + (16 * ks + 4) * B_PVB);
                const bf16x8 a = {al[0], al[1], al[2], al[3], ah[0], ah[1], ah[2], ah[3]};
#pragma unroll
                for (int nt = 0; nt < 4; ++nt) {
                    const s16x4 bl = tr_read(kb + boff + 16 * ks * B_PKB + 64 * nt), bh = tr_read(kb + boff + (16 * ks + 4) * B_PKB + 64 * nt);
                    const bf16x8 bb = {bl[0], bl[1], bl[2], bl[3], bh[0], bh[1], bh[2], bh[3]};
                    acc[nt] = MFMA32(a, bb, acc[nt]);
                }
            }
            if (tid < 128) {
#pragma unroll 8
                for (int s = 0; s < 64; ++s) nacc += Wt[64 * c + s] * bf2f(*(const LAS unsigned short*)(kb + s * B_PKB + tid * 2));
            }
        }
        float* oc = A.out + O_BC + ((size_t)((b * 2 + sd) * 8 + h) * 256) * 128;
#pragma unroll
        for (int nt = 0; nt < 4; ++nt)
#pragma unroll
            for (int r = 0; r < 16; ++r) oc[(size_t)(32 * wave + crow(r, h2)) * 128 + 32 * nt + r32] = acc[nt][r];
        if (tid < 128) A.out[O_BN + ((b * 2 + sd) * 8 + h) * 128 + tid] = nacc;
        if (tid == 0) A.out[O_BM + (b * 2 + sd) * 8 + h] = GT + MT;
        __syncthreads();
    }
#endif
}

constexpr int N_PHASES = 3 + 7 * NLAYER;
#define PH(b) ((MASK >> (b)) & 1)
template <int MASK> __global__ void __launch_bounds__(NTHR, 2) fwd_kernel(Args args) {
    extern __shared__ __attribute__((aligned(16))) unsigned char lds_raw[];
    ldsp lds = (ldsp)lds_raw;
    const int tid0 = threadIdx.x, bid = blockIdx.x, G = gridDim.x;
#define TIDL() ({ int t_ = threadIdx.x; asm volatile("" : "+v"(t_)); t_; })
    const int tid = tid0;
    volatile LAS unsigned* MISC = (volatile LAS unsigned*)(lds + MISC_OFF);
    for (int u = tid; u < 64; u += NTHR) MISC[u] = 0u;
    __syncthreads();
    const int lo = args.ph_lo, hi = args.ph_hi;
    unsigned* ctl = (unsigned*)(args.ws + WS_CTL);
    XcdBarrier bar; bar.bar = ctl + CW_BAR; bar.x = 0; bar.st = nullptr;
    const bool multi = (hi - lo) > 1;
    if (multi) bar = xcd_barrier_post(ctl + CW_BAR, MISC + 8);
#define IN(k) (lo <= (k) && (k) < hi)
#define SEAM(k) do { if (IN(k) && IN((k) + 1)) xcd_barrier(bar); } while (0)
    unsigned char* ws = args.ws;
    bf16* Hb = (bf16*)(ws + WS_H); bf16* QKVb = (bf16*)(ws + WS_QKV); bf16* Ob = (bf16*)(ws + WS_O); float* Yb = (float*)(ws + WS_Y); bf16* Ub = (bf16*)(ws + WS_U);

    if (PH(0) && IN(0)) { p0a_prologue(args, lds, G, bid, TIDL()); } SEAM(0);
    if (PH(1) && IN(1)) { p0b_modreduce(args, G, bid, TIDL()); } SEAM(1);
    if (PH(2) && IN(2)) { RowP P; P.Y = nullptr; P.mod_gate = 0; P.Lg = 0; P.gpost = 0; P.has_next = 1; P.Ln = 0; P.gpre = 0; P.mod_shift = 0; P.do_gates = 0; row_phase(args, P, lds, G, bid, TIDL()); } SEAM(2);

    for (int L = 0; L < NLAYER; ++L) {
        const int base = 3 + 7 * L;
        if (PH(3) && IN(base)) {
            pg8::EpiInProj E; E.O = QKVb; E.rtab = (const float*)(ws + WS_ROPE);
            const bf16* Wt; int N;
            if (L == 0)      { Wt = (const bf16*)(ws + W_AIN); N = 6144; E.ck = args.out + O_AK; E.cv = args.out + O_AV; E.kc0 = 2048; E.vc0 = 4096; E.kw = 2048; E.rope_cols = 4096; }
            else if (L == 1) { Wt = (const bf16*)(ws + W_BIN); N = 6144; E.ck = nullptr; E.cv = nullptr; E.kc0 = 0; E.vc0 = 0; E.kw = 0; E.rope_cols = 0; }
            else if (L == 2) { Wt = (const bf16*)(ws + W_CIN); N = 6144; E.ck = args.out + O_CK; E.cv = args.out + O_CV; E.kc0 = 2048; E.vc0 = 4096; E.kw = 2048; E.rope_cols = 0; }
            else             { Wt = (const bf16*)(ws + W_DIN); N = 3072; E.ck = args.out + O_DK; E.cv = args.out + O_DV; E.kc0 = 2048; E.vc0 = 2560; E.kw = 512; E.rope_cols = 2560; }
            E.ldc = N;
            pg8::Gemm g{Hb, Wt, NTOK, N, DM}; pg8::StaticOrder S; S.init(NTOK, N, G, bid);
            pg8::gemm_phase<pg8::EpiInProj, pg8::StaticOrder, true, true>((LAS unsigned char*)lds, g, S, E);
        }
        SEAM(base);
        if (IN(base + 1)) {
            if (PH(4) && L == 0) phaseA(args, lds, G, bid, TIDL());
            if (PH(5) && L == 1) phaseB(args, lds, G, bid, TIDL());
            if (PH(6) && L == 2) phaseC(args, lds, G, bid, TIDL());
            if (PH(7) && L == 3) phaseD(args, lds, G, bid, TIDL());
        }
        SEAM(base + 1);
        if (PH(8) && IN(base + 2)) {
            const size_t wo = L == 0 ? W_AOUT : (L == 1 ? W_BOUT : (L == 2 ? W_COUT : W_DOUT));
            pg8::Gemm g{Ob, (const bf16*)(ws + wo), NTOK, DM, DM}; pg8::StaticOrder S; S.init(NTOK, DM, G, bid);
            pg8::EpiF32 E{Yb, DM};
            pg8::gemm_phase<pg8::EpiF32, pg8::StaticOrder, true, true>((LAS unsigned char*)lds, g, S, E);
        }
        SEAM(base + 2);
        if (PH(2) && IN(base + 3)) { RowP P; P.Y = Yb; P.mod_gate = 2; P.Lg = L; P.gpost = L * 4 + 1; P.has_next = 1; P.Ln = L; P.gpre = L * 4 + 2; P.mod_shift = 3; P.do_gates = 0; row_phase(args, P, lds, G, bid, TIDL()); }
        SEAM(base + 3);
        if (PH(9) && IN(base + 4)) {
            pg8::Gemm g{Hb, (const bf16*)(ws + W_FF1) + (size_t)L * DM * DFF, NTOK, DFF, DM}; pg8::StaticOrder S; S.init(NTOK, DFF, G, bid);
            pg8::EpiSqRelu E{Ub, DFF};
            pg8::gemm_phase<pg8::EpiSqRelu, pg8::StaticOrder, true, true>((LAS unsigned char*)lds, g, S, E);
        }
        SEAM(base + 4);
        if (PH(10) && IN(base + 5)) {
            pg8::Gemm g{Ub, (const bf16*)(ws + W_FF2) + (size_t)L * DM * DFF, NTOK, DM, DFF}; pg8::StaticOrder S; S.init(NTOK, DM, G, bid);
            pg8::EpiF32 E{Yb, DM};
            pg8::gemm_phase<pg8::EpiF32, pg8::StaticOrder, true, true>((LAS unsigned char*)lds, g, S, E);
        }
        SEAM(base + 5);
        if (PH(2) && IN(base + 6)) { RowP P; P.Y = Yb; P.mod_gate = 5; P.Lg = L; P.gpost = L * 4 + 3; P.has_next = (L + 1 < NLAYER); P.Ln = L + 1; P.gpre = (L + 1) * 4; P.mod_shift = 0; P.do_gates = (L + 1 == 1); row_phase(args, P, lds, G, bid, TIDL()); }
        SEAM(base + 6);
    }
#undef IN
#undef SEAM
}

#ifndef MK_PER_PHASE
#define MK_PER_PHASE 0
#endif
template <int MASK> static int setup_kernel() {
    if (hipFuncSetAttribute((const void*)fwd_kernel<MASK>, hipFuncAttributeMaxDynamicSharedMemorySize, LDS_BYTES) != hipSuccess) { fprintf(stderr, "kernel_launch: hipFuncSetAttribute failed (mask %x)\n", MASK); return -1; }
    return 0;
}
template <int MASK> static void launch_range(const Args& a, int grid, hipStream_t stream) { hipLaunchKernelGGL(fwd_kernel<MASK>, dim3(grid), dim3(NTHR), LDS_BYTES, stream, a); }
extern "C" void kernel_launch(void* const* d_in, const int* in_sizes, int n_in, void* d_out, int out_size, void* d_ws, size_t ws_size, hipStream_t stream) {
    static int grid = 0;
    if (grid == 0) {
        if (n_in != 32 || out_size != (int)O_END || ws_size < WS_END) { fprintf(stderr, "kernel_launch: unexpected shapes: n_in %d out %d ws %zu (need %zu)\n", n_in, out_size, ws_size, (size_t)WS_END); grid = -1; return; }
        int dev = 0, cus = 0;
        if (hipGetDevice(&dev) != hipSuccess || hipDeviceGetAttribute(&cus, hipDeviceAttributeMultiprocessorCount, dev) != hipSuccess) { grid = -1; return; }
#if MK_PER_PHASE
        if (setup_kernel<1>() || setup_kernel<2>() || setup_kernel<4>() || setup_kernel<8>() || setup_kernel<16>() || setup_kernel<32>() || setup_kernel<64>() || setup_kernel<128>() || setup_kernel<256>() || setup_kernel<512>() || setup_kernel<1024>()) { grid = -1; return; }
#else
        if (setup_kernel<0xFFFF>()) { grid = -1; return; }
#endif
        (void)hipGetLastError();
        grid = cus;
    }
    if (grid < 0) return;
    (void)hipMemsetAsync((char*)d_ws + WS_CTL, 0, CTL_ZERO_BYTES, stream);
    Args a{};
    for (int i = 0; i < 32; ++i) a.in[i] = (const float*)d_in[i];
    a.out = (float*)d_out; a.ws = (unsigned char*)d_ws;
#if MK_PER_PHASE
    for (int p = 0; p < N_PHASES; ++p) {
        a.ph_lo = p; a.ph_hi = p + 1;
        if (p == 0) launch_range<1>(a, grid, stream);
        else if (p == 1) launch_range<2>(a, grid, stream);
        else if (p == 2) launch_range<4>(a, grid, stream);
        else { const int L = (p - 3) / 7, k = (p - 3) % 7;
            if (k == 0) launch_range<8>(a, grid, stream);
            else if (k == 1) { if (L == 0) launch_range<16>(a, grid, stream); else if (L == 1) launch_range<32>(a, grid, stream); else if (L == 2) launch_range<64>(a, grid, stream); else launch_range<128>(a, grid, stream); }
            else if (k == 2) launch_range<256>(a, grid, stream);
            else if (k == 3 || k == 6) launch_range<4>(a, grid, stream);
            else if (k == 4) launch_range<512>(a, grid, stream);
            else launch_range<1024>(a, grid, stream);
        }
    }
#else
    a.ph_lo = 0; a.ph_hi = N_PHASES; launch_range<0xFFFF>(a, grid, stream);
#endif
    const hipError_t le = hipPeekAtLastError();
    if (le != hipSuccess) fprintf(stderr, "kernel_launch: launch failed: %s\n", hipGetErrorName(le));
}
```

Measured before the change: 4.332 ms.

## Pipeline attention K/V with direct-to-LDS DMA and use bf16 GEMM outputs

Attention loops now stream K/V tiles through a 4-deep LDS ring using global_load_lds DMA with XOR swizzles and transposed LDS reads, add lazy softmax rescaling, and fold the scale into exp2. The out-proj and FF2 GEMMs write bf16 instead of fp32 intermediates, and the row phase processes two rows per wave with loads issued first. Also adds register-staged transposes, deeper unroll in the mod reduce, and DUP/dry-run profiling hooks that are off by default. The aim is to hide global load latency and halve intermediate traffic, at the cost of more LDS, bf16 rounding of residual updates, and higher complexity.

```diff
diff --git a/kernel.hip b/kernel.hip
--- a/kernel.hip
+++ b/kernel.hip
@@ -48,7 +48,7 @@
                     for (int n = 0; n < 2; ++n) *(f32x4*)(rowp + bj * HALF + n * 16) = acc[ai][bj][m][n]; }
     }
 };
-struct EpiSqRelu {
+template <bool ACT> struct EpiBf16 {
     static constexpr bool PERM = true, AFTER_DRAIN = false;
     bf16_t* O; int ldc;
     __device__ __forceinline__ void operator()(const f32x4 (&acc)[2][2][4][2], const Unit& u, int wr, int wc, int fr, int fq) const {
@@ -60,7 +60,7 @@
 #pragma unroll
                 for (int bj = 0; bj < 2; ++bj) { f32x4 v0 = acc[ai][bj][m][0], v1 = acc[ai][bj][m][1];
 #pragma unroll
-                    for (int e = 0; e < 4; ++e) { const float a = fmaxf(v0[e], 0.f), b = fmaxf(v1[e], 0.f); v0[e] = a * a; v1[e] = b * b; }
+                    for (int e = 0; e < 4; ++e) { if (ACT) { const float a = fmaxf(v0[e], 0.f), b = fmaxf(v1[e], 0.f); v0[e] = a * a; v1[e] = b * b; } }
                     u32x4 w; w.x = cvt_pk_bf16(v0[0], v0[1]); w.y = cvt_pk_bf16(v0[2], v0[3]); w.z = cvt_pk_bf16(v1[0], v1[1]); w.w = cvt_pk_bf16(v1[2], v1[3]);
                     *(u32x4*)(rowp + bj * HALF) = w; } }
     }
@@ -256,7 +256,7 @@
 
 constexpr size_t O_YP = 0, O_AK = 16777216, O_AV = 25165824, O_BC = 33554432, O_BN = 41943040, O_BM = 41975808, O_CK = 41976064, O_CV = 50364672, O_DK = 58753280, O_DV = 60850432, O_END = 62947584;
 
-constexpr int LDS_PHASE_BYTES = 155648;
+constexpr int LDS_PHASE_BYTES = 162816;
 constexpr int MISC_OFF = LDS_PHASE_BYTES;
 constexpr int LDS_BYTES = LDS_PHASE_BYTES + 256;
 
@@ -352,8 +352,11 @@
 
 DI void transpose_item(const float* W, int K, int N, int ld, bf16* WT, LAS float* scr, int item, int lane) {
     const int nblk = N / 32, kb = item / nblk, nb = item % nblk, k0 = 64 * kb, n0 = 32 * nb;
-#pragma unroll 8
-    for (int i = 0; i < 32; ++i) { const int kk = 2 * i + (lane >> 5); scr[kk * 33 + (lane & 31)] = W[(size_t)(k0 + kk) * ld + n0 + (lane & 31)]; }
+    float v[32];
+#pragma unroll
+    for (int i = 0; i < 32; ++i) { const int kk = 2 * i + (lane >> 5); v[i] = W[(size_t)(k0 + kk) * ld + n0 + (lane & 31)]; }
+#pragma unroll
+    for (int i = 0; i < 32; ++i) { const int kk = 2 * i + (lane >> 5); scr[kk * 33 + (lane & 31)] = v[i]; }
     asm volatile("s_waitcnt lgkmcnt(0)" ::: "memory");
     const int c = lane & 7;
 #pragma unroll
@@ -413,7 +416,7 @@
         f32x4 acc[5];
 #pragma unroll
         for (int c = 0; c < 5; ++c) acc[c] = (f32x4){0.f, 0.f, 0.f, 0.f};
-#pragma unroll 4
+#pragma unroll 8
         for (int k = 0; k < 256; ++k) {
             const f32x4 w = *(const f32x4*)(wm + (size_t)k * NMODC);
             const int kk = ks * 256 + k;
@@ -438,7 +441,7 @@
 }
 
 struct RowP {
-    const float* Y;
+    const bf16* Y;
     int mod_gate;
     int Lg;
     int gpost;
@@ -447,44 +450,46 @@
     int gpre;
     int mod_shift;
     int do_gates;
+    int dry;
 };
-DI void row_phase(const Args& A, const RowP& P, ldsp lds, int G, int bid, int tid) {
-    const int lane = tid & 63, wave = tid >> 6;
-    const int gw = bid * NWAVES + wave, NGW = G * NWAVES;
-    float* X = A.out; bf16* H = (bf16*)(A.ws + WS_H);
+DI void row_load(const Args& A, const RowP& P, int r, int lane, f32x4 (&x)[8], u32x2 (&yw)[8]) {
+    const float* src = P.Y == nullptr ? (r < NCTX ? A.in[0] + (size_t)r * DM : A.in[1] + (size_t)(r - NCTX) * DM) : A.out + (size_t)r * DM;
+#pragma unroll
+    for (int j = 0; j < 8; ++j) x[j] = *(const f32x4*)(src + 4 * lane + 256 * j);
+    if (P.Y != nullptr) {
+#pragma unroll
+        for (int j = 0; j < 8; ++j) yw[j] = *(const u32x2*)(P.Y + (size_t)r * DM + 4 * lane + 256 * j);
+    }
+}
+DI void row_proc(const Args& A, const RowP& P, ldsp lds, int r, int lane, int wave, f32x4 (&x)[8], const u32x2 (&yw)[8]) {
+    bf16* H = (bf16*)(A.ws + WS_H);
+    float* Xw = P.dry ? (float*)(A.ws + WS_U) : A.out; bf16* Hw = P.dry ? (bf16*)(A.ws + WS_U + 64 * MiB) : H;
     const float* mod = (const float*)(A.ws + WS_MOD); const float* gn = A.in[15];
-    for (int r = gw; r < NTOK; r += NGW) {
-        const int cond = r < NCTX ? 0 : 1 + ((r - NCTX) >> 10);
-        f32x4 x[8];
-        if (P.Y == nullptr) {
-            const float* src = r < NCTX ? A.in[0] + (size_t)r * DM : A.in[1] + (size_t)(r - NCTX) * DM;
-#pragma unroll
-            for (int j = 0; j < 8; ++j) x[j] = *(const f32x4*)(src + 4 * lane + 256 * j);
-        } else {
-            f32x4 y[8]; float ss = 0.f;
-#pragma unroll
-            for (int j = 0; j < 8; ++j) { y[j] = *(const f32x4*)(P.Y + (size_t)r * DM + 4 * lane + 256 * j); ss += (y[j][0] * y[j][0] + y[j][1] * y[j][1]) + (y[j][2] * y[j][2] + y[j][3] * y[j][3]); }
-            const float rs = 1.0f / sqrtf(wave_sum(ss) * (1.f / DM) + RMS_EPS);
-            const float* gate = mod + ((size_t)(P.Lg * 5 + cond) * 6 + P.mod_gate) * DM; const float* gp = gn + (size_t)P.gpost * DM;
-#pragma unroll
-            for (int j = 0; j < 8; ++j) { const f32x4 xv = *(const f32x4*)(X + (size_t)r * DM + 4 * lane + 256 * j);
-                const f32x4 gt = *(const f32x4*)(gate + 4 * lane + 256 * j), gg = *(const f32x4*)(gp + 4 * lane + 256 * j);
-                x[j] = xv + gt * (y[j] * rs * gg); }
-        }
-#pragma unroll
-        for (int j = 0; j < 8; ++j) *(f32x4*)(X + (size_t)r * DM + 4 * lane + 256 * j) = x[j];
-        if (P.has_next) {
-            float ss = 0.f;
-#pragma unroll
-            for (int j = 0; j < 8; ++j) ss += (x[j][0] * x[j][0] + x[j][1] * x[j][1]) + (x[j][2] * x[j][2] + x[j][3] * x[j][3]);
-            const float rs = 1.0f / sqrtf(wave_sum(ss) * (1.f / DM) + RMS_EPS);
-            const float* sh = mod + ((size_t)(P.Ln * 5 + cond) * 6 + P.mod_shift) * DM; const float* sc = sh + DM; const float* gp = gn + (size_t)P.gpre * DM;
-#pragma unroll
-            for (int j = 0; j < 8; ++j) { const f32x4 gg = *(const f32x4*)(gp + 4 * lane + 256 * j), s1 = *(const f32x4*)(sc + 4 * lane + 256 * j), s0 = *(const f32x4*)(sh + 4 * lane + 256 * j);
-                x[j] = (x[j] * rs * gg) * (1.0f + s1) + s0;
-                u32x2 o; o.x = pk2(x[j][0], x[j][1]); o.y = pk2(x[j][2], x[j][3]);
-                *(u32x2*)(H + (size_t)r * DM + 4 * lane + 256 * j) = o; }
-            if (P.do_gates) {
+    const int cond = r < NCTX ? 0 : 1 + ((r - NCTX) >> 10);
+    if (P.Y != nullptr) {
+        f32x4 y[8]; float ss = 0.f;
+#pragma unroll
+        for (int j = 0; j < 8; ++j) { y[j] = (f32x4){bflo(yw[j].x), bfhi(yw[j].x), bflo(yw[j].y), bfhi(yw[j].y)}; ss += (y[j][0] * y[j][0] + y[j][1] * y[j][1]) + (y[j][2] * y[j][2] + y[j][3] * y[j][3]); }
+        const float rs = 1.0f / sqrtf(wave_sum(ss) * (1.f / DM) + RMS_EPS);
+        const float* gate = mod + ((size_t)(P.Lg * 5 + cond) * 6 + P.mod_gate) * DM; const float* gp = gn + (size_t)P.gpost * DM;
+#pragma unroll
+        for (int j = 0; j < 8; ++j) { const f32x4 gt = *(const f32x4*)(gate + 4 * lane + 256 * j), gg = *(const f32x4*)(gp + 4 * lane + 256 * j);
+            x[j] = x[j] + gt * (y[j] * rs * gg); }
+    }
+#pragma unroll
+    for (int j = 0; j < 8; ++j) *(f32x4*)(Xw + (size_t)r * DM + 4 * lane + 256 * j) = x[j];
+    if (P.has_next) {
+        float ss = 0.f;
+#pragma unroll
+        for (int j = 0; j < 8; ++j) ss += (x[j][0] * x[j][0] + x[j][1] * x[j][1]) + (x[j][2] * x[j][2] + x[j][3] * x[j][3]);
+        const float rs = 1.0f / sqrtf(wave_sum(ss) * (1.f / DM) + RMS_EPS);
+        const float* sh = mod + ((size_t)(P.Ln * 5 + cond) * 6 + P.mod_shift) * DM; const float* sc = sh + DM; const float* gp = gn + (size_t)P.gpre * DM;
+#pragma unroll
+        for (int j = 0; j < 8; ++j) { const f32x4 gg = *(const f32x4*)(gp + 4 * lane + 256 * j), s1 = *(const f32x4*)(sc + 4 * lane + 256 * j), s0 = *(const f32x4*)(sh + 4 * lane + 256 * j);
+            x[j] = (x[j] * rs * gg) * (1.0f + s1) + s0;
+            u32x2 o; o.x = pk2(x[j][0], x[j][1]); o.y = pk2(x[j][2], x[j][3]);
+            *(u32x2*)(Hw + (size_t)r * DM + 4 * lane + 256 * j) = o; }
+            if (P.do_gates && !P.dry) {
                 LAS float* hrow = (LAS float*)(lds + wave * 8192);
 #pragma unroll
                 for (int j = 0; j < 8; ++j) *(LAS f32x4*)(hrow + 4 * lane + 256 * j) = x[j];
@@ -504,12 +509,24 @@
                 if (lane < 32) ((float*)(A.ws + WS_GATES))[(size_t)r * 32 + lane] = mine + A.in[23][lane];
                 asm volatile("s_waitcnt lgkmcnt(0)" ::: "memory");
             }
-        }
+    }
+}
+DI void row_phase(const Args& A, const RowP& P, ldsp lds, int G, int bid, int tid) {
+    const int lane = tid & 63, wave = tid >> 6;
+    const int gw = bid * NWAVES + wave, NGW = G * NWAVES;
+    for (int r = gw; r < NTOK; r += 2 * NGW) {
+        f32x4 xa[8], xb[8]; u32x2 ya[8], yb[8];
+        const int r2 = r + NGW;
+        row_load(A, P, r, lane, xa, ya);
+        if (r2 < NTOK) row_load(A, P, r2, lane, xb, yb);
+        row_proc(A, P, lds, r, lane, wave, xa, ya);
+        if (r2 < NTOK) row_proc(A, P, lds, r2, lane, wave, xb, yb);
     }
 }
 
 typedef short v4i16_t __attribute__((ext_vector_type(4)));
 DI s16x4 tr_read(ldsp p) { return __builtin_bit_cast(s16x4, __builtin_amdgcn_ds_read_tr16_b64_v4i16((LAS v4i16_t*)p)); }
+template <int OFF> DI s16x4 tr_asm(unsigned addr) { s16x4 r; asm volatile("ds_read_b64_tr_b16 %0, %1 offset:%2" : "=&v"(r) : "v"(addr), "i"(OFF) : "memory"); return r; }
 #define MFMA32(a, b, c) __builtin_amdgcn_mfma_f32_32x32x16_bf16((a), (b), (c), 0, 0, 0)
 
 template <int NS> DI void qk_tile(f32x16& s, ldsp kaddr, const bf16x8 (&qr)[NS]) {
@@ -548,45 +565,86 @@
     for (int i = 0; i < NC / 64; ++i) { const int idx = tid + NTHR * i, row = idx / (NC / 8), c8 = idx % (NC / 8); *(LAS bf16x8*)(dst + row * pb + c8 * 16) = r[i]; }
 }
 
-template <int DQK, int KW, int DV, bool QLDS, class Pol>
-DI void attn_loop(ldsp lds, const Pol& P, const bf16x8 (&qr)[QLDS ? 1 : DQK / 16], ldsp qa, f32x16 (&o)[DV / 32], float& m, float& l, int tid) {
-    constexpr int PKB = KW * 2 + 16, PVB = DV * 2 + 16, KBYTES = 64 * PKB, VBYTES = 64 * PVB, BUF = KBYTES + VBYTES;
-    const int lane = tid & 63, r32 = lane & 31, h2 = lane >> 5, i16 = lane & 15, tq = i16 >> 2, tp = i16 & 3, blk = (lane >> 4) & 1;
-    const int koff = r32 * PKB + P.kcol * 2 + h2 * 16;
-    const int voff = (4 * h2 + tq) * PVB + (16 * blk + 4 * tp) * 2;
-    bf16x8 kst[KW / 64], vst[DV / 64];
+template <int RB> DI int fK(int row) { return RB == 128 ? ((row >> 1) & 7) : (row & 15); }
+template <int RB> DI int fV(int row) { return RB == 128 ? (((row >> 1) & 1) << 2) : ((row & 3) << 2); }
+template <int RB, bool ISV> DI void dma_tile(ldsp dst, const bf16* src, size_t gs, int wave, int lane) {
+    constexpr int NI = 64 * RB / 1024 / 8, SPR = RB / 16, RPP = 1024 / RB;
+    const int pos = wave * 64 + lane, row = pos / SPR, sl = pos % SPR, g = sl ^ (ISV ? fV<RB>(row) : fK<RB>(row));
+    const bf16* lp = src + (size_t)row * gs + g * 8;
+#pragma unroll
+    for (int i = 0; i < NI; ++i)
+        __builtin_amdgcn_global_load_lds((const unsigned*)(lp + (size_t)(8 * i * RPP) * gs), (LAS unsigned*)(dst + (wave + 8 * i) * 1024), 16, 0, 0);
+}
+#define VM_WAIT_N(n) asm volatile("s_waitcnt vmcnt(" #n ")" ::: "memory")
+template <int PIECES> DI void wait_chunks(int rem) {
+    if (rem >= 2) { if constexpr (PIECES == 2) VM_WAIT_N(4); else if constexpr (PIECES == 4) VM_WAIT_N(8); else VM_WAIT_N(12); }
+    else if (rem == 1) { if constexpr (PIECES == 2) VM_WAIT_N(2); else if constexpr (PIECES == 4) VM_WAIT_N(4); else VM_WAIT_N(6); }
+    else VM_WAIT_N(0);
+}
+
+template <int DQK, int KW, int DV, class Pol>
+DI void attn_loop(ldsp lds, const Pol& P, const bf16x8 (&qr)[DQK / 16], f32x16 (&o)[DV / 32], float& m, float& l, int tid) {
+    constexpr int RBK = KW * 2, RBV = DV * 2, KBYTES = 64 * RBK, VBYTES = 64 * RBV, BUF = KBYTES + VBYTES, NS = 4, PD = 3;
+    constexpr int PIECES = (KBYTES + VBYTES) / 8192;
+    const int lane = tid & 63, wave = __builtin_amdgcn_readfirstlane(tid >> 6), r32 = lane & 31, h2 = lane >> 5, i16 = lane & 15, tq = i16 >> 2, tp = i16 & 3, blk = (lane >> 4) & 1;
+    const int kx = fK<RBK>(r32), kg0 = P.kcol / 8 + h2;
+    const int krow = r32 * RBK;
+    const int vbase = (4 * h2 + tq) * RBV + 32 * blk + 8 * tp;
+    const int vx = RBV == 128 ? (tq >> 1) : tq;
     const int n = P.nchunks;
-    { const bf16 *kp, *vp; size_t st; P.src(0, kp, vp, st); stage_ld<KW>(kst, kp, st, tid); stage_ld<DV>(vst, vp, st, tid); }
+    asm volatile("s_waitcnt vmcnt(0) lgkmcnt(0)" ::: "memory");
+#pragma unroll
+    for (int k = 0; k < PD; ++k) if (k < n) { const bf16 *kp, *vp; size_t st; P.src(k, kp, vp, st); ldsp sb = lds + k * BUF; dma_tile<RBK, false>(sb, kp, st, wave, lane); dma_tile<RBV, true>(sb + KBYTES, vp, st, wave, lane); }
     for (int c = 0; c < n; ++c) {
-        ldsp kb = lds + (c & 1) * BUF; ldsp vb = kb + KBYTES;
-        stage_st<KW>(kst, kb, PKB, tid); stage_st<DV>(vst, vb, PVB, tid);
-        __syncthreads();
-        if (c + 1 < n) { const bf16 *kp, *vp; size_t st; P.src(c + 1, kp, vp, st); stage_ld<KW>(kst, kp, st, tid); stage_ld<DV>(vst, vp, st, tid); }
+        wait_chunks<PIECES>(n - 1 - c < PD - 1 ? n - 1 - c : PD - 1);
+        __builtin_amdgcn_s_barrier(); asm volatile("" ::: "memory");
+        if (c + PD < n) { const bf16 *kp, *vp; size_t st; P.src(c + PD, kp, vp, st); ldsp sb = lds + ((c + PD) & (NS - 1)) * BUF; dma_tile<RBK, false>(sb, kp, st, wave, lane); dma_tile<RBV, true>(sb + KBYTES, vp, st, wave, lane); }
+        ldsp kb = lds + (c & (NS - 1)) * BUF; ldsp vb = kb + KBYTES;
         if (P.active(c)) {
 #pragma unroll
             for (int kt = 0; kt < 2; ++kt) {
                 f32x16 s0;
-                if constexpr (QLDS) qk_tile_lq<DQK / 16>(s0, kb + koff + 32 * kt * PKB, qa); else qk_tile<DQK / 16>(s0, kb + koff + 32 * kt * PKB, qr);
+#pragma unroll
+                for (int i = 0; i < 16; ++i) s0[i] = 0.f;
+#pragma unroll
+                for (int d0 = 0; d0 < DQK / 16; ++d0) { const bf16x8 a = *(const LAS bf16x8*)(kb + 32 * kt * RBK + krow + (((kg0 + 2 * d0) ^ kx) << 4)); s0 = MFMA32(a, qr[d0], s0); }
                 P.fix(c, kt, s0);
                 float mx = s0[0];
 #pragma unroll
                 for (int r = 1; r < 16; ++r) mx = fmaxf(mx, s0[r]);
-                mx = hmax(mx);
-                const float mn = fmaxf(m, mx), alpha = ex2(m - mn); m = mn;
+                mx = hmax(mx) * P.sc2;
+                if (!__all(mx - m <= 8.0f)) {
+                    const float mn = fmaxf(m, mx), alpha = ex2(m - mn); m = mn; l *= alpha;
+#pragma unroll
+                    for (int d0 = 0; d0 < DV / 32; ++d0)
+#pragma unroll
+                        for (int r = 0; r < 16; ++r) o[d0][r] *= alpha;
+                }
                 float ps = 0.f;
 #pragma unroll
-                for (int r = 0; r < 16; ++r) { s0[r] = ex2(s0[r] - mn); ps += s0[r]; }
-                ps = hsum(ps);
-                l = l * alpha + ps;
-#pragma unroll
-                for (int d0 = 0; d0 < DV / 32; ++d0)
-#pragma unroll
-                    for (int r = 0; r < 16; ++r) o[d0][r] *= alpha;
-                pv_tile<DV / 32>(o, vb + voff + 32 * kt * PVB, PVB, pack8<0>(s0), pack8<1>(s0));
+                for (int r = 0; r < 16; ++r) { s0[r] = ex2(fmaf(s0[r], P.sc2, -m)); ps += s0[r]; }
+                l += hsum(ps);
+                const bf16x8 p0 = pack8<0>(s0), p1 = pack8<1>(s0);
+                const unsigned va0 = (unsigned)(__UINTPTR_TYPE__)vb + (unsigned)((32 * kt) * RBV + vbase);
+#pragma unroll
+                for (int dp = 0; dp < DV / 64; ++dp) {
+                    const unsigned a = va0 + 64 * ((2 * dp) ^ vx), b = va0 + 64 * ((2 * dp + 1) ^ vx);
+                    const s16x4 l0 = tr_asm<0>(a), h0 = tr_asm<8 * RBV>(a), l1 = tr_asm<16 * RBV>(a), h1 = tr_asm<24 * RBV>(a);
+                    const s16x4 m0 = tr_asm<0>(b), n0 = tr_asm<8 * RBV>(b), m1 = tr_asm<16 * RBV>(b), n1 = tr_asm<24 * RBV>(b);
+                    asm volatile("s_waitcnt lgkmcnt(0)" ::: "memory"); __builtin_amdgcn_sched_barrier(0);
+                    const bf16x8 a0 = {l0[0], l0[1], l0[2], l0[3], h0[0], h0[1], h0[2], h0[3]};
+                    const bf16x8 a1 = {l1[0], l1[1], l1[2], l1[3], h1[0], h1[1], h1[2], h1[3]};
+                    const bf16x8 b0 = {m0[0], m0[1], m0[2], m0[3], n0[0], n0[1], n0[2], n0[3]};
+                    const bf16x8 b1 = {m1[0], m1[1], m1[2], m1[3], n1[0], n1[1], n1[2], n1[3]};
+                    o[2 * dp] = MFMA32(a0, p0, o[2 * dp]);
+                    o[2 * dp + 1] = MFMA32(b0, p0, o[2 * dp + 1]);
+                    o[2 * dp] = MFMA32(a1, p1, o[2 * dp]);
+                    o[2 * dp + 1] = MFMA32(b1, p1, o[2 * dp + 1]);
+                }
             }
         }
     }
-    __syncthreads();
+    asm volatile("s_waitcnt lgkmcnt(0)" ::: "memory"); __builtin_amdgcn_s_barrier(); asm volatile("" ::: "memory");
 }
 template <int ND> DI void store_ot(const f32x16 (&o)[ND], float inv, bf16* orow, int h2) {
 #pragma unroll
@@ -597,16 +655,14 @@
 }
 
 struct PolA {
+    static constexpr float sc2 = 0.125f * LOG2E;
     int nchunks, kcol; const bf16* QKV; const bf16* CK; const bf16* CV; int b, h, latent;
     DI void src(int c, const bf16*& kp, const bf16*& vp, size_t& st) const {
         if (latent && c < 8) { const size_t off = ((size_t)(b * 512 + 64 * c) * 16 + h) * 128; kp = CK + off; vp = CV + off; st = 2048; }
         else { const int row = latent ? NCTX + b * 1024 + 64 * (c - 8) : b * 256 + 64 * c; kp = QKV + (size_t)row * 6144 + 2048 + h * 128; vp = kp + 2048; st = 6144; }
     }
     DI bool active(int) const { return true; }
-    DI void fix(int, int, f32x16& s) const {
-#pragma unroll
-        for (int r = 0; r < 16; ++r) s[r] *= 0.125f * LOG2E;
-    }
+    DI void fix(int, int, f32x16&) const {}
 };
 DI void phaseA(const Args& A, ldsp lds, int G, int bid, int tid) {
     const int lane = tid & 63, wave = tid >> 6, r32 = lane & 31, h2 = lane >> 5, j = wave >> 2, wq = wave & 3;
@@ -616,8 +672,10 @@
     for (int u = bid; u < 1024; u += G) {
         PolA P; P.QKV = QKV; P.CK = (const bf16*)(A.ws + WS_CAK); P.CV = (const bf16*)(A.ws + WS_CAV); P.kcol = 64 * j;
         int rowbase;
-        if (u < 512) { P.latent = 0; P.b = u >> 5; P.h = (u >> 1) & 15; P.nchunks = 4; rowbase = P.b * 256 + (u & 1) * 128; }
-        else { const int v = u - 512; P.latent = 1; P.b = v >> 7; P.h = (v >> 3) & 15; P.nchunks = 24; rowbase = NCTX + P.b * 1024 + (v & 7) * 128; }
+        if (u < 512) { const int uu = (G == 256) ? ((((u >> 8) * 128 + (bid & 7) * 16 + (bid >> 4)) << 1) | ((bid >> 3) & 1)) : u;
+            P.latent = 0; P.b = uu >> 5; P.h = (uu >> 1) & 15; P.nchunks = 4; rowbase = P.b * 256 + (uu & 1) * 128; }
+        else { const int v0 = u - 512; const int v = (G == 256) ? ((((v0 >> 8) * 32 + (bid & 7) * 4 + (bid >> 6)) << 3) | ((bid >> 3) & 7)) : v0;
+            P.latent = 1; P.b = v >> 7; P.h = (v >> 3) & 15; P.nchunks = 24; rowbase = NCTX + P.b * 1024 + (v & 7) * 128; }
         const int row = rowbase + 32 * wq + r32;
         bf16x8 qr[4];
 #pragma unroll
@@ -628,7 +686,11 @@
 #pragma unroll
             for (int r = 0; r < 16; ++r) o[d0][r] = 0.f;
         float m = -1e30f, l = 0.f;
-        attn_loop<64, 128, 128, false, PolA>(lds, P, qr, lds, o, m, l, tid);
+        asm volatile("s_waitcnt vmcnt(0)" ::: "memory");
+#pragma unroll
+        for (int d0 = 0; d0 < 4; ++d0) asm volatile("" : "+v"(qr[d0]));
+        asm volatile("" : "+v"(m));
+        attn_loop<64, 128, 128, PolA>(lds, P, qr, o, m, l, tid);
         const float inv = 1.0f / l;
         if (j == 1) {
 #pragma unroll
@@ -639,9 +701,8 @@
         __syncthreads();
         if (j == 0) {
             const float* lp = A.in[20];
-            float d1 = 0.f, d2 = 0.f;
-#pragma unroll 8
-            for (int d = 0; d < 64; ++d) { d1 += lp[(0 * 16 + P.h) * 64 + d] * lp[(1 * 16 + P.h) * 64 + d]; d2 += lp[(2 * 16 + P.h) * 64 + d] * lp[(3 * 16 + P.h) * 64 + d]; }
+            const float d1 = wave_sum(lp[(0 * 16 + P.h) * 64 + lane] * lp[(1 * 16 + P.h) * 64 + lane]);
+            const float d2 = wave_sum(lp[(2 * 16 + P.h) * 64 + lane] * lp[(3 * 16 + P.h) * 64 + lane]);
             const float lam = __expf(d1) - __expf(d2) + lam_init;
             float ss = 0.f;
 #pragma unroll
@@ -662,6 +723,7 @@
 }
 
 struct PolC {
+    static constexpr float sc2 = 0.08838834764831845f * LOG2E;
     int nchunks, kcol; const bf16* QKV; const bf16* CK; const bf16* CV; int b, h, latent;
     int nb, krlo, r, r0, qc, cstart; const LAS float* rpb;
     DI void src(int c, const bf16*& kp, const bf16*& vp, size_t& st) const {
@@ -670,7 +732,6 @@
     }
     DI bool active(int c) const { return !latent || c >= nb || (krlo + c >= r0 && krlo + c < r0 + 8); }
     DI void fix(int c, int kt, f32x16& s) const {
-        const float sc = 0.08838834764831845f;
         if (latent && c < nb) {
             int h2 = (threadIdx.x >> 5) & 1; asm volatile("" : "+v"(h2));
             const int kr = krlo + c;
@@ -679,48 +740,48 @@
             for (int rr = 0; rr < 16; ++rr) { const int kc = 32 * kt + crow(rr, h2); const bool ok = (kc >= cstart) && (kc < cstart + 16);
                 int dc = kc - qc + 15; dc = dc < 0 ? 0 : (dc > 30 ? 30 : dc);
                 const float bias = rpb[drow * 31 + dc];
-                s[rr] = ok ? (s[rr] * sc + bias) * LOG2E : -INFINITY; }
-        } else {
-#pragma unroll
-            for (int rr = 0; rr < 16; ++rr) s[rr] *= sc * LOG2E;
+                s[rr] = ok ? s[rr] + bias : -INFINITY; }
         }
     }
 };
 DI void phaseC(const Args& A, ldsp lds, int G, int bid, int tid) {
     const int lane = tid & 63, wave = __builtin_amdgcn_readfirstlane(tid >> 6), r32 = lane & 31, h2 = lane >> 5;
     const bf16* QKV = (const bf16*)(A.ws + WS_QKV); bf16* O = (bf16*)(A.ws + WS_O);
-    LAS float* rpbL = (LAS float*)(lds + 2 * (64 * 272 + 64 * 272));
-    const ldsp qt = lds + 2 * (64 * 272 + 64 * 272) + 2048;
+    LAS float* rpbL = (LAS float*)(lds + 4 * 32768);
     for (int u = bid; u < 512; u += G) {
         PolC P; P.QKV = QKV; P.CK = (const bf16*)(A.ws + WS_CCK); P.CV = (const bf16*)(A.ws + WS_CCV); P.kcol = 0; P.rpb = rpbL;
         int row;
         if (u < 256) { P.latent = 0; P.b = u >> 4; P.h = u & 15; P.nchunks = 4; row = P.b * 256 + 32 * wave + r32; P.nb = 0; P.krlo = 0; P.r = 0; P.r0 = 0; P.qc = 0; P.cstart = 0; }
-        else { const int v = u - 256; P.latent = 1; P.b = v >> 6; P.h = (v >> 2) & 15; const int R4 = v & 3;
+        else { const int v0 = u - 256; const int v = (G == 256) ? ((((bid & 7) * 8 + (bid >> 5)) << 2) | ((bid >> 3) & 3)) : v0;
+            P.latent = 1; P.b = v >> 6; P.h = (v >> 2) & 15; const int R4 = v & 3;
             const int rlo = 4 * R4, rhi = 4 * R4 + 3;
             const int r0lo = rlo - 4 < 0 ? 0 : (rlo - 4 > 8 ? 8 : rlo - 4), r0hi = rhi - 4 < 0 ? 0 : (rhi - 4 > 8 ? 8 : rhi - 4);
             P.krlo = r0lo; P.nb = r0hi + 8 - r0lo; P.nchunks = P.nb + 8;
             P.r = rlo + (wave >> 1); P.r0 = P.r - 4 < 0 ? 0 : (P.r - 4 > 8 ? 8 : P.r - 4);
             P.qc = 32 * (wave & 1) + r32; P.cstart = P.qc - 8 < 0 ? 0 : (P.qc - 8 > 48 ? 48 : P.qc - 8);
             row = NCTX + P.b * 1024 + P.r * 64 + P.qc;
-            for (int i = tid; i < 15 * 31; i += NTHR) rpbL[i] = A.in[28][(size_t)P.h * 465 + i];
-        }
-        { const bf16* qsrc = QKV + (size_t)(row - 32 * wave - r32) * 6144 + P.h * 128;
-#pragma unroll
-          for (int hh = 0; hh < 4; ++hh) { bf16x8 qs[2]; stage_ld<128>(qs, qsrc + (size_t)64 * hh * 6144, 6144, tid); stage_st<128>(qs, qt + 64 * hh * 272, 272, tid); } }
-        const ldsp qa = qt + (32 * wave + r32) * 272 + h2 * 16;
-        bf16x8 qr[1];
+            for (int i = tid; i < 15 * 31; i += NTHR) rpbL[i] = A.in[28][(size_t)P.h * 465 + i] * 11.313708498984761f;
+        }
+        bf16x8 qr[8];
+#pragma unroll
+        for (int d0 = 0; d0 < 8; ++d0) qr[d0] = *(const bf16x8*)(QKV + (size_t)row * 6144 + P.h * 128 + 16 * d0 + 8 * h2);
         f32x16 o[4];
 #pragma unroll
         for (int d0 = 0; d0 < 4; ++d0)
 #pragma unroll
             for (int r = 0; r < 16; ++r) o[d0][r] = 0.f;
         float m = -1e30f, l = 0.f;
-        attn_loop<128, 128, 128, true, PolC>(lds, P, qr, qa, o, m, l, tid);
+        asm volatile("s_waitcnt vmcnt(0)" ::: "memory");
+#pragma unroll
+        for (int d0 = 0; d0 < 8; ++d0) asm volatile("" : "+v"(qr[d0]));
+        asm volatile("" : "+v"(m));
+        attn_loop<128, 128, 128, PolC>(lds, P, qr, o, m, l, tid);
         store_ot<4>(o, 1.0f / l, O + (size_t)row * DM + P.h * 128, h2);
     }
 }
 
 struct PolD {
+    static constexpr float sc2 = 0.125f * LOG2E;
     int nchunks, kcol; const bf16* QKV; const bf16* CK; const bf16* CV; int b, kvh, latent;
     int nl, kc0, qpos;
     DI void src(int c, const bf16*& kp, const bf16*& vp, size_t& st) const {
@@ -733,10 +794,7 @@
             int h2 = (threadIdx.x >> 5) & 1; asm volatile("" : "+v"(h2));
 #pragma unroll
             for (int rr = 0; rr < 16; ++rr) { const int kpos = 64 * (kc0 + c) + 32 * kt + crow(rr, h2); const int d = qpos - kpos;
-                s[rr] = (d <= 128 && d >= -128) ? s[rr] * (0.125f * LOG2E) : -INFINITY; }
-        } else {
-#pragma unroll
-            for (int rr = 0; rr < 16; ++rr) s[rr] *= 0.125f * LOG2E;
+                s[rr] = (d <= 128 && d >= -128) ? s[rr] : -INFINITY; }
         }
     }
 };
@@ -746,8 +804,10 @@
     for (int u = bid; u < 1024; u += G) {
         PolD P; P.QKV = QKV; P.CK = (const bf16*)(A.ws + WS_CDK); P.CV = (const bf16*)(A.ws + WS_CDV); P.kcol = 0;
         int row;
-        if (u < 512) { P.latent = 0; P.b = u >> 5; P.kvh = (u >> 2) & 7; P.nchunks = 4; P.nl = 0; P.kc0 = 0; P.qpos = 0; row = P.b * 256 + 64 * (u & 3) + 32 * qsub + r32; }
-        else { const int v = u - 512; P.latent = 1; P.b = v >> 7; P.kvh = (v >> 4) & 7; const int qb = v & 15;
+        if (u < 512) { const int uu = (G == 256) ? ((((u >> 8) * 64 + (bid & 7) * 8 + (bid >> 5)) << 2) | ((bid >> 3) & 3)) : u;
+            P.latent = 0; P.b = uu >> 5; P.kvh = (uu >> 2) & 7; P.nchunks = 4; P.nl = 0; P.kc0 = 0; P.qpos = 0; row = P.b * 256 + 64 * (uu & 3) + 32 * qsub + r32; }
+        else { const int v0 = u - 512; const int v = (G == 256) ? ((((v0 >> 8) * 16 + (bid & 7) * 2 + (bid >> 7)) << 4) | ((bid >> 3) & 15)) : v0;
+            P.latent = 1; P.b = v >> 7; P.kvh = (v >> 4) & 7; const int qb = v & 15;
             P.kc0 = qb - 2 < 0 ? 0 : qb - 2; const int kc1 = qb + 3 > 15 ? 15 : qb + 3; P.nl = kc1 - P.kc0 + 1; P.nchunks = P.nl + 8;
             P.qpos = 64 * qb + 32 * qsub + r32; row = NCTX + P.b * 1024 + P.qpos; }
         bf16x8 qr[4];
@@ -759,7 +819,11 @@
 #pragma unroll
             for (int r = 0; r < 16; ++r) o[d0][r] = 0.f;
         float m = A.in[31][P.kvh * 4 + g] * LOG2E, l = 1.0f;
-        attn_loop<64, 64, 64, false, PolD>(lds, P, qr, lds, o, m, l, tid);
+        asm volatile("s_waitcnt vmcnt(0)" ::: "memory");
+#pragma unroll
+        for (int d0 = 0; d0 < 4; ++d0) asm volatile("" : "+v"(qr[d0]));
+        asm volatile("" : "+v"(m));
+        attn_loop<64, 64, 64, PolD>(lds, P, qr, o, m, l, tid);
         store_ot<2>(o, 1.0f / l, O + (size_t)row * DM + P.kvh * 256 + g * 64, h2);
     }
 }
@@ -796,65 +860,158 @@
     }
 }
 
-constexpr int B_PKB = 272, B_PVB = 528, B_KBYTES = 64 * B_PKB, B_VBYTES = 64 * B_PVB, B_BUF = B_KBYTES + B_VBYTES;
-constexpr int B_TAB = 2 * B_BUF;
+constexpr int B_PKB = 272, B_PVB = 576, B_KBYTES = 64 * B_PKB, B_VBYTES = 64 * B_PVB, B_BUF = B_KBYTES + B_VBYTES;
+constexpr int BR_K = 16384, BR_V = 32768, BR_STG = BR_K + BR_V, BR_NS = 3;
+constexpr int BL_ET = BR_NS * BR_STG;
+constexpr int BL_RC = BL_ET + 8192;
+constexpr int BL_AD = BL_RC + 128;
+constexpr int BL_MG = BL_AD + 512;
+constexpr int BL_SX = BL_MG + 1024;
+static_assert(BL_SX + 2048 <= LDS_PHASE_BYTES, "phase B LDS map");
+
+template <int EL> DI void mlstm_scan8(const float* gates, int rowbase, int h, int T, int qb, float m0, ldsp lds, int wave, int lane) {
+    const int dir = wave >> 2, sg = wave & 3, SL = 64 * EL;
+    LAS float* Et = (LAS float*)(lds + BL_ET) + dir * 1024; LAS float* Rc = (LAS float*)(lds + BL_RC) + dir * 16; LAS float* Ad = (LAS float*)(lds + BL_AD) + dir * 64;
+    LAS float* MG = (LAS float*)(lds + BL_MG) + dir * 128; LAS float* sx = (LAS float*)(lds + BL_SX);
+    float gi[EL], gf[EL], pmx[EL];
+#pragma unroll
+    for (int e = 0; e < EL; ++e) { const int p = sg * SL + lane * EL + e, t = dir ? T - 1 - p : p; const float* gr = gates + (size_t)(rowbase + t) * 32 + dir * 16 + h;
+        gi[e] = gr[0]; gf[e] = logsigmoid(gr[8]); }
+    float run = 0.f;
+#pragma unroll
+    for (int e = 0; e < EL; ++e) { run += gf[e]; gf[e] = run; }
+    float pre = run;
+#pragma unroll
+    for (int o = 1; o < 64; o <<= 1) { const float v = __shfl_up(pre, o); if (lane >= o) pre += v; }
+    const float tot = __shfl(pre, 63);
+    pre -= run;
+    float mx = -INFINITY;
+#pragma unroll
+    for (int e = 0; e < EL; ++e) { gf[e] += pre; gi[e] -= gf[e]; mx = fmaxf(mx, gi[e]); pmx[e] = mx; }
+    float pm = mx;
+#pragma unroll
+    for (int o = 1; o < 64; o <<= 1) { const float v = __shfl_up(pm, o); if (lane >= o) pm = fmaxf(pm, v); }
+    const float allm = __shfl(pm, 63);
+    float ex = __shfl_up(pm, 1); if (lane == 0) ex = -INFINITY;
+    if (lane == 0) { sx[wave * 2] = tot; sx[wave * 2 + 1] = allm; }
+    __syncthreads();
+    float cG = 0.f, cM = m0;
+    for (int s2 = 0; s2 < sg; ++s2) { cM = fmaxf(cM, sx[(dir * 4 + s2) * 2 + 1] - cG); cG += sx[(dir * 4 + s2) * 2]; }
+    float cm = mx;
+#pragma unroll
+    for (int o = 1; o < 64 / EL; o <<= 1) cm = fmaxf(cm, __shfl_xor(cm, o));
+    cm -= cG;
+    const int p0 = sg * SL + lane * EL, t0 = dir ? T - 1 - p0 : p0, ch = t0 >> 6;
+    if ((lane & (64 / EL - 1)) == 0) Rc[ch] = cm;
+#pragma unroll
+    for (int e = 0; e < EL; ++e) { const int p = p0 + e, t = dir ? T - 1 - p : p;
+        const float a = gi[e] - cG, Gv = gf[e] + cG, Mv = fmaxf(fmaxf(cM, ex - cG), pmx[e] - cG);
+        Et[t] = ex2((a - cm) * LOG2E);
+        if (ch == qb) { Ad[t & 63] = a; MG[(t & 63) * 2] = Mv; MG[(t & 63) * 2 + 1] = Gv; } }
+}
+
 DI void phaseB(const Args& A, ldsp lds, int G, int bid, int tid) {
     const int lane = tid & 63, wave = __builtin_amdgcn_readfirstlane(tid >> 6), r32 = lane & 31, h2 = lane >> 5, i16 = lane & 15, tq = i16 >> 2, tp = i16 & 3, blk = (lane >> 4) & 1;
     const int qsub = wave & 1, dvh = (wave >> 1) & 1, dir = wave >> 2;
     const bf16* QKV = (const bf16*)(A.ws + WS_QKV); bf16* O = (bf16*)(A.ws + WS_O); const float* gates = (const float*)(A.ws + WS_GATES);
-    LAS float* At = (LAS float*)(lds + B_TAB); LAS float* Mt = At + 2048; LAS float* Gt = Mt + 2048; LAS float* sx = Gt + 2048;
-    ldsp qt = lds + B_TAB + 24576 + 2048;
+    LAS float* At = (LAS float*)(lds + BL_ET); LAS float* Mt = At + 256; LAS float* Gt = Mt + 256;
+    LAS float* sx = (LAS float*)(lds + BL_SX);
     LAS float* xb = (LAS float*)lds;
     const float scale = 0.08838834764831845f;
+    const int kx = r32 & 15, krow = r32 * 256;
+    const int vbase = (4 * h2 + tq) * 512 + 32 * blk + 8 * tp;
     for (int u = bid; u < 1024; u += G) {
         int latent, b, h, qb, T, rowbase;
-        if (u < 512) { latent = 0; b = u >> 5; h = (u >> 2) & 7; qb = u & 3; T = 256; rowbase = b * 256; }
-        else { const int v = u - 512; latent = 1; b = v >> 7; h = (v >> 4) & 7; qb = v & 15; T = 1024; rowbase = NCTX + b * 1024; }
+        if (u < 512) { const int uu = (G == 256) ? ((((u >> 8) * 64 + (bid & 7) * 8 + (bid >> 5)) << 2) | ((bid >> 3) & 3)) : u;
+            latent = 0; b = uu >> 5; h = (uu >> 2) & 7; qb = uu & 3; T = 256; rowbase = b * 256; }
+        else { const int v0 = u - 512; const int v = (G == 256) ? ((((v0 >> 8) * 16 + (bid & 7) * 2 + (bid >> 7)) << 4) | ((bid >> 3) & 15)) : v0;
+            latent = 1; b = v >> 7; h = (v >> 4) & 7; qb = v & 15; T = 1024; rowbase = NCTX + b * 1024; }
         const int nch = T / 64;
-        if (wave < 2) {
-            const float m0 = latent ? A.in[6][(b * 2 + wave) * 8 + h] : 0.f;
-            mlstm_scan(gates, rowbase, h, wave, m0, T, At + wave * 1024, Mt + wave * 1024, Gt + wave * 1024, lane);
-        }
+        { const float m0s = latent ? A.in[6][(b * 2 + dir) * 8 + h] : 0.f;
+          if (latent) mlstm_scan8<4>(gates, rowbase, h, T, qb, m0s, lds, wave, lane); else mlstm_scan8<1>(gates, rowbase, h, T, qb, m0s, lds, wave, lane); }
         __syncthreads();
         const int t = 64 * qb + 32 * qsub + r32, row = rowbase + t;
-        const float Mq = Mt[dir * 1024 + t], Gq = Gt[dir * 1024 + t];
-        { bf16x8 qs[2]; stage_ld<128>(qs, QKV + (size_t)(rowbase + 64 * qb) * 6144 + h * 128, 6144, tid); stage_st<128>(qs, qt, B_PKB, tid); }
-        const ldsp qa = qt + (32 * qsub + r32) * B_PKB + h2 * 16;
+        const float Mq = ((LAS float*)(lds + BL_MG))[dir * 128 + (32 * qsub + r32) * 2], Gq = ((LAS float*)(lds + BL_MG))[dir * 128 + (32 * qsub + r32) * 2 + 1];
+        const LAS float* Et = (const LAS float*)(lds + BL_ET) + dir * 1024; const LAS float* Rc = (const LAS float*)(lds + BL_RC) + dir * 16; const LAS float* Ad = (const LAS float*)(lds + BL_AD) + dir * 64;
+        bf16x8 qr[8];
+#pragma unroll
+        for (int d0 = 0; d0 < 8; ++d0) qr[d0] = *(const bf16x8*)(QKV + (size_t)row * 6144 + h * 128 + 16 * d0 + 8 * h2);
         f32x16 o[4];
 #pragma unroll
         for (int d0 = 0; d0 < 4; ++d0)
 #pragma unroll
             for (int r = 0; r < 16; ++r) o[d0][r] = 0.f;
         float den = 0.f;
-        const int koff = r32 * B_PKB + h2 * 16;
-        const int voff = (4 * h2 + tq) * B_PVB + (16 * blk + 4 * tp) * 2 + dvh * 256;
-        bf16x8 kst[2], vst[4];
-        { const bf16* kp = QKV + (size_t)rowbase * 6144 + 1024 + h * 128; const bf16* vp = QKV + (size_t)rowbase * 6144 + 2048 + h * 256;
-          stage_ld<128>(kst, kp, 6144, tid); stage_ld<256>(vst, vp, 6144, tid); }
+        const bf16* kp0 = QKV + (size_t)rowbase * 6144 + 1024 + h * 128; const bf16* vp0 = QKV + (size_t)rowbase * 6144 + 2048 + h * 256;
+        asm volatile("s_waitcnt vmcnt(0) lgkmcnt(0)" ::: "memory");
+#pragma unroll
+        for (int d0 = 0; d0 < 8; ++d0) asm volatile("" : "+v"(qr[d0]));
+#ifdef DUP_BLOOP
+        for (int rep = 0; rep < 2; ++rep) {
+#pragma unroll
+        for (int d0 = 0; d0 < 4; ++d0)
+#pragma unroll
+            for (int r = 0; r < 16; ++r) o[d0][r] = 0.f;
+        den = 0.f;
+#endif
+#pragma unroll
+        for (int k = 0; k < 2; ++k) { ldsp sb = lds + k * BR_STG; dma_tile<256, false>(sb, kp0 + (size_t)(64 * k) * 6144, 6144, wave, lane); dma_tile<512, true>(sb + BR_K, vp0 + (size_t)(64 * k) * 6144, 6144, wave, lane); }
         for (int c = 0; c < nch; ++c) {
-            ldsp kb = lds + (c & 1) * B_BUF; ldsp vb = kb + B_KBYTES;
-            stage_st<128>(kst, kb, B_PKB, tid); stage_st<256>(vst, vb, B_PVB, tid);
-            __syncthreads();
-            if (c + 1 < nch) { const bf16* kp = QKV + (size_t)(rowbase + 64 * (c + 1)) * 6144 + 1024 + h * 128; const bf16* vp = QKV + (size_t)(rowbase + 64 * (c + 1)) * 6144 + 2048 + h * 256;
-                stage_ld<128>(kst, kp, 6144, tid); stage_ld<256>(vst, vp, 6144, tid); }
+            if (c + 1 < nch) VM_WAIT_N(6); else VM_WAIT_N(0);
+            __builtin_amdgcn_s_barrier(); asm volatile("" ::: "memory");
+            if (c + 2 < nch) { const int stg = (c + 2) % BR_NS; ldsp sb = lds + stg * BR_STG; dma_tile<256, false>(sb, kp0 + (size_t)(64 * (c + 2)) * 6144, 6144, wave, lane); dma_tile<512, true>(sb + BR_K, vp0 + (size_t)(64 * (c + 2)) * 6144, 6144, wave, lane); }
+            ldsp kb = lds + (c % BR_NS) * BR_STG; ldsp vb = kb + BR_K;
             const bool act = dir ? (c >= qb) : (c <= qb);
             if (act) {
+                const bool diag = (c == qb);
+                const float fc = ex2((Rc[c] - Mq) * LOG2E) * scale;
 #pragma unroll
                 for (int kt = 0; kt < 2; ++kt) {
-                    const bool tact = !(c == qb && (dir ? kt < qsub : kt > qsub));
+                    const bool tact = !(diag && (dir ? kt < qsub : kt > qsub));
                     if (tact) {
-                        f32x16 s; qk_tile_lq<8>(s, kb + koff + 32 * kt * B_PKB, qa);
-                        const bool diag = (c == qb); int h2l = h2; asm volatile("" : "+v"(h2l));
-#pragma unroll
-                        for (int r = 0; r < 16; ++r) { const int si = 64 * c + 32 * kt + crow(r, h2l);
-                            const float w = ex2((At[dir * 1024 + si] - Mq) * LOG2E);
-                            const bool ok = !diag || (dir ? si >= t : si <= t);
-                            const float p = ok ? s[r] * scale * w : 0.f; s[r] = p; den += p; }
-                        pv_tile<4>(o, vb + voff + 32 * kt * B_PVB, B_PVB, pack8<0>(s), pack8<1>(s));
+                        f32x16 s;
+#pragma unroll
+                        for (int i = 0; i < 16; ++i) s[i] = 0.f;
+#pragma unroll
+                        for (int d0 = 0; d0 < 8; ++d0) { const bf16x8 a = *(const LAS bf16x8*)(kb + 32 * kt * 256 + krow + (((h2 + 2 * d0) ^ kx) << 4)); s = MFMA32(a, qr[d0], s); }
+                        int h2l = h2; asm volatile("" : "+v"(h2l));
+                        if (!diag) {
+#pragma unroll
+                            for (int g = 0; g < 4; ++g) { const f32x4 e4 = *(const LAS f32x4*)(Et + 64 * c + 32 * kt + 8 * g + 4 * h2l);
+#pragma unroll
+                                for (int j = 0; j < 4; ++j) { const float p = s[4 * g + j] * (e4[j] * fc); s[4 * g + j] = p; den += p; } }
+                        } else {
+#pragma unroll
+                            for (int g = 0; g < 4; ++g) { const f32x4 a4 = *(const LAS f32x4*)(Ad + 32 * kt + 8 * g + 4 * h2l);
+#pragma unroll
+                                for (int j = 0; j < 4; ++j) { const int si = 64 * c + 32 * kt + 8 * g + 4 * h2l + j; const float w = ex2((a4[j] - Mq) * LOG2E);
+                                    const bool ok = dir ? si >= t : si <= t; const float p = ok ? s[4 * g + j] * scale * w : 0.f; s[4 * g + j] = p; den += p; } }
+                        }
+                        const bf16x8 p0 = pack8<0>(s), p1 = pack8<1>(s);
+                        const unsigned va0 = (unsigned)(__UINTPTR_TYPE__)vb + (unsigned)((32 * kt) * 512 + vbase);
+#pragma unroll
+                        for (int dp = 0; dp < 2; ++dp) {
+                            const unsigned a = va0 + 64 * ((4 * dvh + 2 * dp) ^ tq), bq = va0 + 64 * ((4 * dvh + 2 * dp + 1) ^ tq);
+                            const s16x4 l0 = tr_asm<0>(a), h0 = tr_asm<8 * 512>(a), l1 = tr_asm<16 * 512>(a), h1 = tr_asm<24 * 512>(a);
+                            const s16x4 m0 = tr_asm<0>(bq), n0 = tr_asm<8 * 512>(bq), m1 = tr_asm<16 * 512>(bq), n1 = tr_asm<24 * 512>(bq);
+                            asm volatile("s_waitcnt lgkmcnt(0)" ::: "memory"); __builtin_amdgcn_sched_barrier(0);
+                            const bf16x8 a0 = {l0[0], l0[1], l0[2], l0[3], h0[0], h0[1], h0[2], h0[3]};
+                            const bf16x8 a1 = {l1[0], l1[1], l1[2], l1[3], h1[0], h1[1], h1[2], h1[3]};
+                            const bf16x8 b0 = {m0[0], m0[1], m0[2], m0[3], n0[0], n0[1], n0[2], n0[3]};
+                            const bf16x8 b1 = {m1[0], m1[1], m1[2], m1[3], n1[0], n1[1], n1[2], n1[3]};
+                            o[2 * dp] = MFMA32(a0, p0, o[2 * dp]);
+                            o[2 * dp + 1] = MFMA32(b0, p0, o[2 * dp + 1]);
+                            o[2 * dp] = MFMA32(a1, p1, o[2 * dp]);
+                            o[2 * dp + 1] = MFMA32(b1, p1, o[2 * dp + 1]);
+                        }
                     }
                 }
             }
         }
+        asm volatile("s_waitcnt lgkmcnt(0)" ::: "memory"); __builtin_amdgcn_s_barrier(); asm volatile("" ::: "memory");
+#ifdef DUP_BLOOP
+        }
+#endif
         den = hsum(den);
 #ifndef NO_BSTATE
         if (latent) {
@@ -866,21 +1023,20 @@
 #pragma unroll
                 for (int r = 0; r < 16; ++r) tmp[r] = 0.f;
 #pragma unroll
-                for (int ds = 0; ds < 8; ++ds) { const bf16x8 a = *(const bf16x8*)(SC + (size_t)d0 * 32 * 128 + 16 * ds); const bf16x8 qf = *(const LAS bf16x8*)(qa + 32 * ds); tmp = MFMA32(a, qf, tmp); }
+                for (int ds = 0; ds < 8; ++ds) { const bf16x8 a = *(const bf16x8*)(SC + (size_t)d0 * 32 * 128 + 16 * ds); tmp = MFMA32(a, qr[ds], tmp); }
 #pragma unroll
                 for (int r = 0; r < 16; ++r) o[d0][r] += coef * tmp[r]; }
             const float* n0 = A.in[5] + ((b * 2 + dir) * 8 + h) * 128 + 8 * h2;
             float dot = 0.f;
 #pragma unroll
-            for (int ds = 0; ds < 8; ++ds) { const bf16x8 qf = *(const LAS bf16x8*)(qa + 32 * ds);
-#pragma unroll
-                for (int jj = 0; jj < 8; ++jj) dot += bf2f((unsigned short)qf[jj]) * n0[16 * ds + jj]; }
+            for (int ds = 0; ds < 8; ++ds)
+#pragma unroll
+                for (int jj = 0; jj < 8; ++jj) dot += bf2f((unsigned short)qr[ds][jj]) * n0[16 * ds + jj];
             dot = hsum(dot);
             den += coef * dot;
         }
 #endif
         const float hinv = 1.0f / fmaxf(fabsf(den), __expf(-(Gq + Mq)));
-        __syncthreads();
         if (dir == 1) {
 #pragma unroll
             for (int d0 = 0; d0 < 4; ++d0)
@@ -975,6 +1131,10 @@
 
 constexpr int N_PHASES = 3 + 7 * NLAYER;
 #define PH(b) ((MASK >> (b)) & 1)
+#ifndef DUPMASK
+#define DUPMASK 0
+#endif
+#define DUP(b) (((DUPMASK >> (b)) & 1) ? 2 : 1)
 template <int MASK> __global__ void __launch_bounds__(NTHR, 2) fwd_kernel(Args args) {
     extern __shared__ __attribute__((aligned(16))) unsigned char lds_raw[];
     ldsp lds = (ldsp)lds_raw;
@@ -992,11 +1152,12 @@
 #define IN(k) (lo <= (k) && (k) < hi)
 #define SEAM(k) do { if (IN(k) && IN((k) + 1)) xcd_barrier(bar); } while (0)
     unsigned char* ws = args.ws;
-    bf16* Hb = (bf16*)(ws + WS_H); bf16* QKVb = (bf16*)(ws + WS_QKV); bf16* Ob = (bf16*)(ws + WS_O); float* Yb = (float*)(ws + WS_Y); bf16* Ub = (bf16*)(ws + WS_U);
-
-    if (PH(0) && IN(0)) { p0a_prologue(args, lds, G, bid, TIDL()); } SEAM(0);
+    bf16* Hb = (bf16*)(ws + WS_H); bf16* QKVb = (bf16*)(ws + WS_QKV); bf16* Ob = (bf16*)(ws + WS_O); bf16* Yb = (bf16*)(ws + WS_Y); bf16* Ub = (bf16*)(ws + WS_U);
+
+    if (DUP(12) == 2 && multi) { for (int rep = 0; rep < 32; ++rep) xcd_barrier(bar); }
+    if (PH(0) && IN(0)) { for (int rep = 0; rep < DUP(0); ++rep) { p0a_prologue(args, lds, G, bid, TIDL()); __syncthreads(); } } SEAM(0);
     if (PH(1) && IN(1)) { p0b_modreduce(args, G, bid, TIDL()); } SEAM(1);
-    if (PH(2) && IN(2)) { RowP P; P.Y = nullptr; P.mod_gate = 0; P.Lg = 0; P.gpost = 0; P.has_next = 1; P.Ln = 0; P.gpre = 0; P.mod_shift = 0; P.do_gates = 0; row_phase(args, P, lds, G, bid, TIDL()); } SEAM(2);
+    if (PH(2) && IN(2)) { RowP P; P.Y = nullptr; P.mod_gate = 0; P.Lg = 0; P.gpost = 0; P.has_next = 1; P.Ln = 0; P.gpre = 0; P.mod_shift = 0; P.do_gates = 0; P.dry = 0; row_phase(args, P, lds, G, bid, TIDL()); } SEAM(2);
 
     for (int L = 0; L < NLAYER; ++L) {
         const int base = 3 + 7 * L;
@@ -1009,44 +1170,47 @@
             else             { Wt = (const bf16*)(ws + W_DIN); N = 3072; E.ck = args.out + O_DK; E.cv = args.out + O_DV; E.kc0 = 2048; E.vc0 = 2560; E.kw = 512; E.rope_cols = 2560; }
             E.ldc = N;
             pg8::Gemm g{Hb, Wt, NTOK, N, DM}; pg8::StaticOrder S; S.init(NTOK, N, G, bid);
-            pg8::gemm_phase<pg8::EpiInProj, pg8::StaticOrder, true, true>((LAS unsigned char*)lds, g, S, E);
+            for (int rep = 0; rep < DUP(3); ++rep) { pg8::gemm_phase<pg8::EpiInProj, pg8::StaticOrder, false, true>((LAS unsigned char*)lds, g, S, E); __syncthreads(); }
         }
         SEAM(base);
-        if (IN(base + 1)) {
+        if (IN(base + 1)) { for (int rep = 0; rep < DUP(4 + L); ++rep) {
             if (PH(4) && L == 0) phaseA(args, lds, G, bid, TIDL());
             if (PH(5) && L == 1) phaseB(args, lds, G, bid, TIDL());
             if (PH(6) && L == 2) phaseC(args, lds, G, bid, TIDL());
             if (PH(7) && L == 3) phaseD(args, lds, G, bid, TIDL());
-        }
+        } }
         SEAM(base + 1);
         if (PH(8) && IN(base + 2)) {
             const size_t wo = L == 0 ? W_AOUT : (L == 1 ? W_BOUT : (L == 2 ? W_COUT : W_DOUT));
             pg8::Gemm g{Ob, (const bf16*)(ws + wo), NTOK, DM, DM}; pg8::StaticOrder S; S.init(NTOK, DM, G, bid);
-            pg8::EpiF32 E{Yb, DM};
-            pg8::gemm_phase<pg8::EpiF32, pg8::StaticOrder, true, true>((LAS unsigned char*)lds, g, S, E);
+            pg8::EpiBf16<false> E{Yb, DM};
+            for (int rep = 0; rep < DUP(8); ++rep) { pg8::gemm_phase<pg8::EpiBf16<false>, pg8::StaticOrder, true, true>((LAS unsigned char*)lds, g, S, E); __syncthreads(); }
         }
         SEAM(base + 2);
-        if (PH(2) && IN(base + 3)) { RowP P; P.Y = Yb; P.mod_gate = 2; P.Lg = L; P.gpost = L * 4 + 1; P.has_next = 1; P.Ln = L; P.gpre = L * 4 + 2; P.mod_shift = 3; P.do_gates = 0; row_phase(args, P, lds, G, bid, TIDL()); }
+        if (PH(2) && IN(base + 3)) { RowP P; P.Y = Yb; P.mod_gate = 2; P.Lg = L; P.gpost = L * 4 + 1; P.has_next = 1; P.Ln = L; P.gpre = L * 4 + 2; P.mod_shift = 3; P.do_gates = 0; P.dry = 1; if (DUP(2) == 2) { row_phase(args, P, lds, G, bid, TIDL()); __syncthreads(); } P.dry = 0; row_phase(args, P, lds, G, bid, TIDL()); }
         SEAM(base + 3);
         if (PH(9) && IN(base + 4)) {
             pg8::Gemm g{Hb, (const bf16*)(ws + W_FF1) + (size_t)L * DM * DFF, NTOK, DFF, DM}; pg8::StaticOrder S; S.init(NTOK, DFF, G, bid);
-            pg8::EpiSqRelu E{Ub, DFF};
-            pg8::gemm_phase<pg8::EpiSqRelu, pg8::StaticOrder, true, true>((LAS unsigned char*)lds, g, S, E);
+            pg8::EpiBf16<true> E{Ub, DFF};
+            for (int rep = 0; rep < DUP(9); ++rep) { pg8::gemm_phase<pg8::EpiBf16<true>, pg8::StaticOrder, false, true>((LAS unsigned char*)lds, g, S, E); __syncthreads(); }
         }
         SEAM(base + 4);
         if (PH(10) && IN(base + 5)) {
             pg8::Gemm g{Ub, (const bf16*)(ws + W_FF2) + (size_t)L * DM * DFF, NTOK, DM, DFF}; pg8::StaticOrder S; S.init(NTOK, DM, G, bid);
-            pg8::EpiF32 E{Yb, DM};
-            pg8::gemm_phase<pg8::EpiF32, pg8::StaticOrder, true, true>((LAS unsigned char*)lds, g, S, E);
+            pg8::EpiBf16<false> E{Yb, DM};
+            for (int rep = 0; rep < DUP(10); ++rep) { pg8::gemm_phase<pg8::EpiBf16<false>, pg8::StaticOrder, true, true>((LAS unsigned char*)lds, g, S, E); __syncthreads(); }
         }
         SEAM(base + 5);
-        if (PH(2) && IN(base + 6)) { RowP P; P.Y = Yb; P.mod_gate = 5; P.Lg = L; P.gpost = L * 4 + 3; P.has_next = (L + 1 < NLAYER); P.Ln = L + 1; P.gpre = (L + 1) * 4; P.mod_shift = 0; P.do_gates = (L + 1 == 1); row_phase(args, P, lds, G, bid, TIDL()); }
+        if (PH(2) && IN(base + 6)) { RowP P; P.Y = Yb; P.mod_gate = 5; P.Lg = L; P.gpost = L * 4 + 3; P.has_next = (L + 1 < NLAYER); P.Ln = L + 1; P.gpre = (L + 1) * 4; P.mod_shift = 0; P.do_gates = (L + 1 == 1); P.dry = 1; if (DUP(2) == 2) { row_phase(args, P, lds, G, bid, TIDL()); __syncthreads(); } P.dry = 0; row_phase(args, P, lds, G, bid, TIDL()); }
         SEAM(base + 6);
     }
 #undef IN
 #undef SEAM
 }
 
+#ifndef FULLMASK
+#define FULLMASK 0xFFFF
+#endif
 #ifndef MK_PER_PHASE
 #define MK_PER_PHASE 0
 #endif
@@ -1064,7 +1228,7 @@
 #if MK_PER_PHASE
         if (setup_kernel<1>() || setup_kernel<2>() || setup_kernel<4>() || setup_kernel<8>() || setup_kernel<16>() || setup_kernel<32>() || setup_kernel<64>() || setup_kernel<128>() || setup_kernel<256>() || setup_kernel<512>() || setup_kernel<1024>()) { grid = -1; return; }
 #else
-        if (setup_kernel<0xFFFF>()) { grid = -1; return; }
+        if (setup_kernel<FULLMASK>()) { grid = -1; return; }
 #endif
         (void)hipGetLastError();
         grid = cus;
@@ -1090,7 +1254,7 @@
         }
     }
 #else
-    a.ph_lo = 0; a.ph_hi = N_PHASES; launch_range<0xFFFF>(a, grid, stream);
+    a.ph_lo = 0; a.ph_hi = N_PHASES; launch_range<FULLMASK>(a, grid, stream);
 #endif
     const hipError_t le = hipPeekAtLastError();
     if (le != hipSuccess) fprintf(stderr, "kernel_launch: launch failed: %s\n", hipGetErrorName(le));
```

New measurement: 4.138 ms. 4.5% less time.
